# Kernel tuning notes

Hardware: AMD Instinct MI355X
Metric: run time of the kernel (lower is better)

The kernel has to match this reference:

```python
"""One inference step of a hybrid diffusion / flow-matching backbone (DEPTH = 4 interleaved layers).

Layer i uses token mixer (i mod 3): 0 = bidirectional S5 diagonal SSM (+GLU),
1 = chunked gMLP spatial gating, 2 = short gated convolution. Each mixer is followed
by a squared-ReLU MLP. Every sub-layer is pre-RMSNorm with adaLN shift/scale/gate from
SiLU(cond) through a per-layer linear map. Latent tokens are modulated by c (per request)
and context tokens by the learned c_ctx. Context tokens read only context tokens. Latent
S5 scans start from the final context scan state of the same direction. Conv and chunk-MLP
mixers treat context and latent as separate sequences.

Inputs:
  x_prompt      (BATCH, SEQ, D_MODEL)            context tokens of new requests (group i)
  x_sample      (DEC_BATCH, DEC_SEQ, D_MODEL)    noisy latent grid tokens (group ii)
  state_ssm_re  (DEC_BATCH, N_SSM_LAYERS, 2, SSM_GROUPS, SSM_STATE)  cached final context
  state_ssm_im  (same)                            S5 states (real / imag), dir 0 = fwd, 1 = bwd
  c             (DEC_BATCH, D_MODEL)             conditioning vectors of group (ii)
  c_ctx         (D_MODEL,)                       learned context modulation vector
  ... weights.
Outputs (tuple):
  y_prompt      (BATCH, SEQ, D_MODEL)
  y_sample      (DEC_BATCH, DEC_SEQ, D_MODEL)
  new_state_re  (BATCH, N_SSM_LAYERS, 2, SSM_GROUPS, SSM_STATE)
  new_state_im  (BATCH, N_SSM_LAYERS, 2, SSM_GROUPS, SSM_STATE)
"""
import math
import jax, jax.numpy as jnp
from jax import lax

D_MODEL = 1024
BATCH = 32
SEQ = 256
DEPTH = 4
DEC_BATCH = 4
DEC_SEQ = 1024

GRID_W = 64
N_MIXERS = 3
N_SSM_LAYERS = (DEPTH + 2) // 3
N_GMLP_LAYERS = (DEPTH + 1) // 3
N_CONV_LAYERS = DEPTH // 3

SSM_WIDTH = D_MODEL
SSM_GROUP = 16
SSM_GROUPS = SSM_WIDTH // SSM_GROUP
SSM_STATE = 64
N_DIR = 2
DT_MIN = 1e-3
DT_MAX = 1e-1

GMLP_WIDTH = 2 * D_MODEL
GMLP_CHUNK = 128
GMLP_GROUP_DIM = 128
GMLP_GROUPS = GMLP_WIDTH // GMLP_GROUP_DIM

CONV_WIDTH = 3
FFN_HIDDEN = 4 * D_MODEL
N_MOD = 6
EPS = 1e-6


def rms_norm(x, g):
    xf = x.astype(jnp.float32)
    y = xf * lax.rsqrt(jnp.mean(xf * xf, axis=-1, keepdims=True) + EPS)
    return (y * g.astype(jnp.float32)).astype(x.dtype)


def layer_norm_plain(x):
    xf = x.astype(jnp.float32)
    mu = jnp.mean(xf, axis=-1, keepdims=True)
    xc = xf - mu
    return (xc * lax.rsqrt(jnp.mean(xc * xc, axis=-1, keepdims=True) + EPS)).astype(x.dtype)


def adaln(cond, w, b):
    m = jax.nn.silu(cond) @ w + b
    return jnp.split(m[:, None, :], N_MOD, axis=-1)


def modulate(h, shift, scale):
    return h * (1.0 + scale) + shift


def grid_pos_embed(n_tokens):
    rows = n_tokens // GRID_W
    t = jnp.arange(rows * GRID_W)
    r = (t // GRID_W).astype(jnp.float32)
    col = (t % GRID_W).astype(jnp.float32)
    quarter = D_MODEL // 4
    freq = 1.0 / (10000.0 ** (jnp.arange(quarter, dtype=jnp.float32) / quarter))
    ar = r[:, None] * freq
    ac = col[:, None] * freq
    return jnp.concatenate([jnp.sin(ar), jnp.cos(ar), jnp.sin(ac), jnp.cos(ac)], axis=-1)


def cmul(ar, ai, br, bi):
    return ar * br - ai * bi, ar * bi + ai * br


def _scan_combine(e1, e2):
    a1r, a1i, b1r, b1i = e1
    a2r, a2i, b2r, b2i = e2
    ar, ai = cmul(a2r, a2i, a1r, a1i)
    br, bi = cmul(a2r, a2i, b1r, b1i)
    return ar, ai, br + b2r, bi + b2i


def zoh(lam_re, lam_im, log_dt, b_re, b_im):
    dt = jnp.exp(log_dt.astype(jnp.float32))[..., None]
    lr = lam_re.astype(jnp.float32)
    li = lam_im.astype(jnp.float32)
    mag = jnp.exp(lr * dt)
    ab_re = mag * jnp.cos(li * dt)
    ab_im = mag * jnp.sin(li * dt)
    den = lr * lr + li * li
    nr, ni = cmul(ab_re - 1.0, ab_im, lr, -li)
    f_re, f_im = nr / den, ni / den
    bb_re, bb_im = cmul(f_re[..., None], f_im[..., None], b_re.astype(jnp.float32), b_im.astype(jnp.float32))
    return ab_re, ab_im, bb_re, bb_im


def ssm_mixer(h, w_in, lam_re, lam_im, log_dt, b_re, b_im, c_re, c_im, d_skip, w_out, h0_re, h0_im):
    """Bidirectional S5 over positions. h (B,L,D). h0 (B,2,G,N) or None (zero start).
    Returns output (B,L,D) and per-direction state sequences (B,L,G,N) re/im."""
    bsz, length, _ = h.shape
    u = (h @ w_in).astype(jnp.float32)
    ug = u.reshape(bsz, length, SSM_GROUPS, SSM_GROUP)
    ab_re, ab_im, bb_re, bb_im = zoh(lam_re, lam_im, log_dt, b_re, b_im)
    bu_re = jnp.einsum('blgp,kgnp->kblgn', ug, bb_re)
    bu_im = jnp.einsum('blgp,kgnp->kblgn', ug, bb_im)
    y = d_skip.astype(jnp.float32) * u
    states = []
    for k, rev in ((0, False), (1, True)):
        a_re = jnp.broadcast_to(ab_re[k][None, None], bu_re[k].shape)
        a_im = jnp.broadcast_to(ab_im[k][None, None], bu_im[k].shape)
        acr, aci, sr, si = lax.associative_scan(_scan_combine, (a_re, a_im, bu_re[k], bu_im[k]), reverse=rev, axis=1)
        if h0_re is not None:
            pr, pim = cmul(acr, aci, h0_re[:, k][:, None].astype(jnp.float32), h0_im[:, k][:, None].astype(jnp.float32))
            sr, si = sr + pr, si + pim
        yk = (jnp.einsum('blgn,gpn->blgp', sr, c_re[k].astype(jnp.float32))
              - jnp.einsum('blgn,gpn->blgp', si, c_im[k].astype(jnp.float32)))
        y = y + yk.reshape(bsz, length, SSM_WIDTH)
        states.append((sr, si))
    z = jax.nn.gelu(y.astype(h.dtype))
    a, g = jnp.split(z @ w_out, 2, axis=-1)
    return a * jax.nn.sigmoid(g), states[0], states[1]


def gmlp_mixer(h, w_in, w_s, b_s, w_out):
    bsz, length, _ = h.shape
    z = jax.nn.gelu(h @ w_in)
    u, v = jnp.split(z, 2, axis=-1)
    v = layer_norm_plain(v)
    vc = v.reshape(bsz, length // GMLP_CHUNK, GMLP_CHUNK, GMLP_GROUPS, GMLP_GROUP_DIM)
    s = jnp.einsum('gpq,bcqgd->bcpgd', w_s, vc) + b_s.T[None, None, :, :, None]
    return (u * s.reshape(bsz, length, GMLP_WIDTH)) @ w_out


def conv_mixer(h, w_in, conv_w, w_out):
    gb, gc, xh = jnp.split(h @ w_in, 3, axis=-1)
    y = lax.conv_general_dilated(gc * xh, conv_w[:, None, :], window_strides=(1,),
                                 padding=((CONV_WIDTH // 2, CONV_WIDTH // 2),),
                                 dimension_numbers=('NWC', 'WIO', 'NWC'),
                                 feature_group_count=D_MODEL)
    return (gb * y) @ w_out


def sqrelu_ffn(h, w1, w2):
    return jnp.square(jax.nn.relu(h @ w1)) @ w2


def setup_inputs(seed: int = 0) -> dict:
    key = jax.random.key(seed)
    ks = jax.random.split(key, 32)
    f32 = jnp.float32

    def nrm(k, shape, scale):
        return jax.random.normal(k, shape, f32) * scale

    n_idx = jnp.arange(SSM_STATE, dtype=f32)
    ssm_shape = (N_SSM_LAYERS, N_DIR, SSM_GROUPS, SSM_STATE)
    return {
        "x_prompt": nrm(ks[0], (BATCH, SEQ, D_MODEL), 1.0),
        "x_sample": nrm(ks[1], (DEC_BATCH, DEC_SEQ, D_MODEL), 1.0),
        "state_ssm_re": nrm(ks[2], (DEC_BATCH, N_SSM_LAYERS, N_DIR, SSM_GROUPS, SSM_STATE), 0.05),
        "state_ssm_im": nrm(ks[3], (DEC_BATCH, N_SSM_LAYERS, N_DIR, SSM_GROUPS, SSM_STATE), 0.05),
        "c": nrm(ks[4], (DEC_BATCH, D_MODEL), 1.0),
        "c_ctx": nrm(ks[5], (D_MODEL,), 1.0),
        "w_mod": nrm(ks[6], (DEPTH, D_MODEL, N_MOD * D_MODEL), 0.5 * D_MODEL ** -0.5),
        "b_mod": nrm(ks[7], (DEPTH, N_MOD * D_MODEL), 0.01),
        "g_mix": 1.0 + nrm(ks[8], (DEPTH, D_MODEL), 0.02),
        "g_ffn": 1.0 + nrm(ks[9], (DEPTH, D_MODEL), 0.02),
        "ffn_w1": nrm(ks[10], (DEPTH, D_MODEL, FFN_HIDDEN), D_MODEL ** -0.5),
        "ffn_w2": nrm(ks[11], (DEPTH, FFN_HIDDEN, D_MODEL), FFN_HIDDEN ** -0.5),
        "ssm_w_in": nrm(ks[12], (N_SSM_LAYERS, D_MODEL, SSM_WIDTH), D_MODEL ** -0.5),
        "ssm_lam_re": -0.5 + nrm(ks[13], ssm_shape, 0.01),
        "ssm_lam_im": math.pi * n_idx + nrm(ks[14], ssm_shape, 0.01),
        "ssm_log_dt": jax.random.uniform(ks[15], (N_SSM_LAYERS, N_DIR, SSM_GROUPS), f32,
                                         minval=math.log(DT_MIN), maxval=math.log(DT_MAX)),
        "ssm_b_re": nrm(ks[16], ssm_shape + (SSM_GROUP,), (2.0 * SSM_GROUP) ** -0.5),
        "ssm_b_im": nrm(ks[17], ssm_shape + (SSM_GROUP,), (2.0 * SSM_GROUP) ** -0.5),
        "ssm_c_re": nrm(ks[18], (N_SSM_LAYERS, N_DIR, SSM_GROUPS, SSM_GROUP, SSM_STATE), (2.0 * SSM_STATE) ** -0.5),
        "ssm_c_im": nrm(ks[19], (N_SSM_LAYERS, N_DIR, SSM_GROUPS, SSM_GROUP, SSM_STATE), (2.0 * SSM_STATE) ** -0.5),
        "ssm_d": nrm(ks[20], (N_SSM_LAYERS, SSM_WIDTH), 1.0),
        "ssm_w_out": nrm(ks[21], (N_SSM_LAYERS, SSM_WIDTH, 2 * D_MODEL), SSM_WIDTH ** -0.5),
        "gmlp_w_in": nrm(ks[22], (N_GMLP_LAYERS, D_MODEL, 2 * GMLP_WIDTH), D_MODEL ** -0.5),
        "gmlp_w_s": nrm(ks[23], (N_GMLP_LAYERS, GMLP_GROUPS, GMLP_CHUNK, GMLP_CHUNK), GMLP_CHUNK ** -0.5),
        "gmlp_b_s": 1.0 + nrm(ks[24], (N_GMLP_LAYERS, GMLP_GROUPS, GMLP_CHUNK), 0.02),
        "gmlp_w_out": nrm(ks[25], (N_GMLP_LAYERS, GMLP_WIDTH, D_MODEL), GMLP_WIDTH ** -0.5),
        "conv_w_in": nrm(ks[26], (N_CONV_LAYERS, D_MODEL, 3 * D_MODEL), D_MODEL ** -0.5),
        "conv_w": nrm(ks[27], (N_CONV_LAYERS, CONV_WIDTH, D_MODEL), CONV_WIDTH ** -0.5),
        "conv_w_out": nrm(ks[28], (N_CONV_LAYERS, D_MODEL, D_MODEL), D_MODEL ** -0.5),
        "g_final": 1.0 + nrm(ks[29], (D_MODEL,), 0.02),
    }


def reference(x_prompt, x_sample, state_ssm_re, state_ssm_im, c, c_ctx, w_mod, b_mod, g_mix, g_ffn,
              ffn_w1, ffn_w2, ssm_w_in, ssm_lam_re, ssm_lam_im, ssm_log_dt, ssm_b_re, ssm_b_im,
              ssm_c_re, ssm_c_im, ssm_d, ssm_w_out, gmlp_w_in, gmlp_w_s, gmlp_b_s, gmlp_w_out,
              conv_w_in, conv_w, conv_w_out, g_final):
    xp = x_prompt
    n_lat = x_sample.shape[1]
    xs = x_sample + grid_pos_embed(n_lat).astype(x_sample.dtype)[None]
    cond_p = c_ctx[None, :]
    new_re, new_im = [], []
    for i in range(DEPTH):
        kind, j = i % N_MIXERS, i // N_MIXERS
        mp = adaln(cond_p, w_mod[i], b_mod[i])
        ms = adaln(c, w_mod[i], b_mod[i])
        hp = modulate(rms_norm(xp, g_mix[i]), mp[0], mp[1])
        hs = modulate(rms_norm(xs, g_mix[i]), ms[0], ms[1])
        if kind == 0:
            sp = (ssm_w_in[j], ssm_lam_re[j], ssm_lam_im[j], ssm_log_dt[j], ssm_b_re[j], ssm_b_im[j],
                  ssm_c_re[j], ssm_c_im[j], ssm_d[j], ssm_w_out[j])
            op, (fr, fi), (br, bi) = ssm_mixer(hp, *sp, None, None)
            os_, _, _ = ssm_mixer(hs, *sp, state_ssm_re[:, j], state_ssm_im[:, j])
            new_re.append(jnp.stack([fr[:, -1], br[:, 0]], axis=1))
            new_im.append(jnp.stack([fi[:, -1], bi[:, 0]], axis=1))
        elif kind == 1:
            op = gmlp_mixer(hp, gmlp_w_in[j], gmlp_w_s[j], gmlp_b_s[j], gmlp_w_out[j])
            os_ = gmlp_mixer(hs, gmlp_w_in[j], gmlp_w_s[j], gmlp_b_s[j], gmlp_w_out[j])
        else:
            op = conv_mixer(hp, conv_w_in[j], conv_w[j], conv_w_out[j])
            os_ = conv_mixer(hs, conv_w_in[j], conv_w[j], conv_w_out[j])
        xp = xp + mp[2] * op.astype(xp.dtype)
        xs = xs + ms[2] * os_.astype(xs.dtype)
        xp = xp + mp[5] * sqrelu_ffn(modulate(rms_norm(xp, g_ffn[i]), mp[3], mp[4]), ffn_w1[i], ffn_w2[i])
        xs = xs + ms[5] * sqrelu_ffn(modulate(rms_norm(xs, g_ffn[i]), ms[3], ms[4]), ffn_w1[i], ffn_w2[i])
    y_prompt = rms_norm(xp, g_final)
    y_sample = rms_norm(xs, g_final)
    return (y_prompt, y_sample, jnp.stack(new_re, axis=1), jnp.stack(new_im, axis=1))
```

## Files before the change

### kernel.hip

```cpp
#include <hip/hip_runtime.h>
#include <cstdio>
#include <cstdint>
#include <hip/hip_cooperative_groups.h>
namespace mk {
namespace cg = cooperative_groups;
#define LAS __attribute__((address_space(3)))
#define GAS __attribute__((address_space(1)))
typedef unsigned short bf16_t;
typedef short bf16x8 __attribute__((ext_vector_type(8)));
typedef short s16x4 __attribute__((ext_vector_type(4)));
typedef float f32x4 __attribute__((ext_vector_type(4)));
typedef float f32x2 __attribute__((ext_vector_type(2)));
typedef unsigned u32x4 __attribute__((ext_vector_type(4)));
typedef unsigned u32x2 __attribute__((ext_vector_type(2)));
typedef _Float16 h16_t;
typedef _Float16 h16x4 __attribute__((ext_vector_type(4)));
typedef _Float16 h16x8 __attribute__((ext_vector_type(8)));
typedef float f32x8 __attribute__((ext_vector_type(8)));

constexpr int D = 1024, M = 12288, MP = 8192, FF = 4096, NCH = 768;
constexpr float EPS = 1e-6f;
constexpr int BM = 256, BK = 64, HALF = 128, HTB = HALF * BK * 2, STAGE_BYTES = 8 * HTB, NXCD = 8, WGM = 8;

typedef __bf16 bf16x2_t __attribute__((ext_vector_type(2)));
__device__ __forceinline__ unsigned cvt_pk_bf16(float lo, float hi) { const f32x2 v = {lo, hi}; const bf16x2_t b = __builtin_convertvector(v, bf16x2_t); return __builtin_bit_cast(unsigned, b); }
__device__ __forceinline__ unsigned f2bf(float f) { unsigned u = __builtin_bit_cast(unsigned, f); return (u + 0x7fffu + ((u >> 16) & 1u)) >> 16; }
__device__ __forceinline__ float bf_lo(unsigned w) { return __uint_as_float(w << 16); }
__device__ __forceinline__ float bf_hi(unsigned w) { return __uint_as_float(w & 0xffff0000u); }
__device__ __forceinline__ float rcp_f(float x) { return __builtin_amdgcn_rcpf(x); }
__device__ __forceinline__ float rsq_f(float x) { return __builtin_amdgcn_rsqf(x); }
__device__ __forceinline__ float gelu_tanh(float x) {
    const float t = x * x * (0.044715f * -2.0f * 0.7978845608028654f * 1.4426950408889634f) + (-2.0f * 0.7978845608028654f * 1.4426950408889634f);
    return x * rcp_f(1.0f + __builtin_amdgcn_exp2f(x * t));
}
__device__ __forceinline__ float sigmoid_f(float x) { return rcp_f(1.0f + __builtin_amdgcn_exp2f(x * -1.4426950408889634f)); }
__device__ __forceinline__ int lane_id() { int r; asm volatile("v_mbcnt_lo_u32_b32 %0, -1, 0\n\tv_mbcnt_hi_u32_b32 %0, -1, %0" : "=v"(r)); return r; }
__device__ __forceinline__ int cond_of_pm(int pm) { return pm < 32 ? 0 : 1 + ((pm - 32) >> 2); }
__device__ __forceinline__ int cond_of_row(int row) { return row < MP ? 0 : 1 + ((row - MP) >> 10); }

__host__ __device__ __forceinline__ int lds_byte(int r, int c) { const int st = (r >> 4) * 2 + (c >> 5), rr = r & 15, cc = c & 31, ob = rr * 64 + cc * 2; return st * 1024 + (ob ^ (((ob >> 9) & 1) << 5)); }
__host__ __device__ __forceinline__ void stage_rc(int b, int& R, int& C) { const int st = b / 1024, sb = b % 1024, swz = sb ^ (((sb >> 9) & 1) << 5); R = (st >> 1) * 16 + swz / 64; C = (st & 1) * 32 + (swz % 64) / 2; }
__host__ __device__ __forceinline__ int perm32(int rho) { const int n = rho >> 4, i = rho & 15; return 8 * (i >> 2) + 4 * n + (i & 3); }

struct Unit { int pm, pn; };
struct Gemm { const GAS char* A; const GAS char* Bt; int K; int lda; int ldb; size_t kstepA, hstepA, tstepA; int mode; };
struct ARowMajor { static __device__ __forceinline__ unsigned voff(int R, int C, int lda) { return (unsigned)(R * lda + C) * 2u; } };
struct AGroupChunk { static __device__ __forceinline__ unsigned voff(int R, int C, int) { return (unsigned)((((C >> 4) * NCH + (R >> 4)) * 256) + (R & 15) * 16 + (C & 15)) * 2u; } };
__device__ inline Gemm gemm_rowmajor(const GAS void* A, int lda, const GAS void* Bt, int ldb, int K) {
    Gemm g; g.A = (const GAS char*)A; g.Bt = (const GAS char*)Bt; g.K = K; g.lda = lda; g.ldb = ldb; g.kstepA = BK * 2; g.hstepA = (size_t)HALF * lda * 2; g.tstepA = 2 * g.hstepA; g.mode = 0; return g; }
__device__ inline Gemm gemm_groupchunk(const GAS void* A, const GAS void* Bt, int ldb, int K) {
    Gemm g; g.A = (const GAS char*)A; g.Bt = (const GAS char*)Bt; g.K = K; g.lda = 0; g.ldb = ldb; g.kstepA = (size_t)4 * NCH * 256 * 2; g.hstepA = 8 * 256 * 2; g.tstepA = 16 * 256 * 2; g.mode = 0; return g; }

struct StaticOrder {
    int nM, nN, nwg, G, c;
    __host__ __device__ void init(int M_, int N_, int G_, int c_) { nM = M_ / BM; nN = N_ / BM; nwg = nM * nN; G = G_; c = c_; }
    __host__ __device__ bool next(int i, Unit& u) const {
        const long L = (long)i * G + c; if (L >= nwg) return false;
        int wgid = (int)L; { const int q = nwg / NXCD, r = nwg % NXCD, xcd = wgid % NXCD, off = wgid / NXCD; wgid = (xcd < r ? xcd * (q + 1) : r * (q + 1) + (xcd - r) * q) + off; }
        const int nig = WGM * nN, gid = wgid / nig, fm = gid * WGM, gsz = (nM - fm) < WGM ? (nM - fm) : WGM;
        u.pm = fm + ((wgid % nig) % gsz); u.pn = (wgid % nig) / gsz; return true;
    }
};
struct SsmOrder {
    int G, c;
    __host__ __device__ bool next(int i, Unit& u) const { const int L = i * G + c; if (L >= 192) return false; u.pm = L; u.pn = L / 3; return true; }
};

template <class Epi, class AL, class Sched>
__device__ __forceinline__ void gemm_phase(LAS unsigned char* lds, const Gemm g, const Sched& S, const Epi& E, int wave_) {
    int tid = wave_ * 64 + lane_id(); asm volatile("" : "+v"(tid));
    const int wid = __builtin_amdgcn_readfirstlane(tid >> 6), lane = tid & 63, wr = wid >> 2, wc = wid & 3, fr = lane & 15, fq = lane >> 4;
    const int K = g.K, nt = K / BK;
    unsigned voffA[2], voffB[2];
#pragma unroll
    for (int i = 0; i < 2; ++i) { int R, C; stage_rc(tid * 16 + i * 8192, R, C); const int Rb = Epi::PERM ? ((R & ~31) + perm32(R & 31)) : R;
        voffA[i] = AL::voff(R, C, g.lda); voffB[i] = (unsigned)(Rb * g.ldb + C) * 2u; }
    const size_t kstepA = g.kstepA, hstepA = g.hstepA, tstepA = g.tstepA;
    const size_t kstepB = (size_t)(BK * 2), hstepB = (size_t)HALF * g.ldb * 2, tstepB = 2 * hstepB;
    const unsigned ldsw = (unsigned)wid * 1024u;
    const int aoff = lds_byte(wr * 64 + fr, fq * 8), boff = lds_byte(wc * 32 + fr, fq * 8);
#define PG8_SA(b, h) (((b) * 2 + (h)) * HTB)
#define PG8_SB(b, h) ((4 + (b) * 2 + (h)) * HTB)
#define PG8_STAGE(bufoff, gbase, voff) do { _Pragma("unroll") for (int _i = 0; _i < 2; ++_i) \
        __builtin_amdgcn_global_load_lds((const GAS unsigned*)((const GAS char*)(gbase) + (voff)[_i]), (LAS unsigned*)(lds + (bufoff) + ldsw + _i * 8192), 16, 0, 0); } while (0)
#define PG8_LDA(dst, b, h) do { _Pragma("unroll") for (int m = 0; m < 4; ++m) _Pragma("unroll") for (int k = 0; k < 2; ++k) dst[m][k] = *(const LAS bf16x8*)(lds + PG8_SA(b, h) + aoff + m * 2048 + k * 1024); } while (0)
#define PG8_LDB(dst, b, h) do { _Pragma("unroll") for (int n = 0; n < 2; ++n) _Pragma("unroll") for (int k = 0; k < 2; ++k) dst[n][k] = *(const LAS bf16x8*)(lds + PG8_SB(b, h) + boff + n * 2048 + k * 1024); } while (0)
#define PG8_MMA(ai, bj, At, Bt) do { __builtin_amdgcn_s_setprio(1); _Pragma("unroll") for (int m = 0; m < 4; ++m) _Pragma("unroll") for (int n = 0; n < 2; ++n) _Pragma("unroll") for (int k = 0; k < 2; ++k) \
        acc[ai][bj][m][n] = __builtin_amdgcn_mfma_f32_16x16x32_bf16(Bt[n][k], At[m][k], acc[ai][bj][m][n], 0, 0, 0); __builtin_amdgcn_s_setprio(0); } while (0)
#define PG8_WAIT_V(n) asm volatile("s_waitcnt vmcnt(" #n ")" ::: "memory")
#define PG8_WAIT_L(n) asm volatile("s_waitcnt lgkmcnt(" #n ")" ::: "memory")
#define PG8_BAR __builtin_amdgcn_s_barrier()
#define PG8_SCHED __builtin_amdgcn_sched_barrier(0)
    Unit cur, nxt; int ui = 0;
    if (!S.next(0, cur)) return;
    f32x4 acc[2][2][4][2];
#pragma unroll
    for (int a = 0; a < 2; ++a)
#pragma unroll
        for (int b = 0; b < 2; ++b)
#pragma unroll
            for (int m = 0; m < 4; ++m)
#pragma unroll
                for (int n = 0; n < 2; ++n) acc[a][b][m][n] = (f32x4){0.f, 0.f, 0.f, 0.f};
    bf16x8 At[4][2], B0[2][2], B1[2][2];
    const GAS char* cA = g.A + (size_t)cur.pm * tstepA; const GAS char* cB = g.Bt + (size_t)cur.pn * tstepB;
    PG8_STAGE(PG8_SB(0, 0), cB, voffB); PG8_STAGE(PG8_SB(0, 1), cB + hstepB, voffB); PG8_STAGE(PG8_SA(0, 0), cA, voffA); PG8_STAGE(PG8_SA(0, 1), cA + hstepA, voffA);
    if (wr == 1) PG8_BAR;
    PG8_WAIT_V(2); PG8_BAR;
    PG8_STAGE(PG8_SB(1, 0), cB + kstepB, voffB); PG8_STAGE(PG8_SA(1, 0), cA + kstepA, voffA); PG8_STAGE(PG8_SB(1, 1), cB + hstepB + kstepB, voffB);
    PG8_WAIT_V(6); PG8_BAR;
    for (;;) {
        const bool has_next = S.next(ui + 1, nxt);
        const GAS char* nA = has_next ? g.A + (size_t)nxt.pm * tstepA : cA; const GAS char* nB = has_next ? g.Bt + (size_t)nxt.pn * tstepB : cB;
        for (int t = 0; t < nt; t += 2) {
            const bool last = (t == nt - 2);
            const GAS char* a1 = cA + (size_t)(t + 1) * kstepA;
            const GAS char* a2 = last ? nA : cA + (size_t)(t + 2) * kstepA; const GAS char* b2 = last ? nB : cB + (size_t)(t + 2) * kstepB;
            const GAS char* a3 = a2 + kstepA; const GAS char* b3 = b2 + kstepB;
            PG8_LDB(B0, 0, 0); PG8_LDB(B1, 0, 1); PG8_SCHED; PG8_LDA(At, 0, 0); PG8_STAGE(PG8_SA(1, 1), a1 + hstepA, voffA);
            PG8_WAIT_V(8); PG8_WAIT_L(0); PG8_BAR; PG8_MMA(0, 0, At, B0); PG8_MMA(0, 1, At, B1); PG8_BAR; PG8_SCHED;
            PG8_LDA(At, 0, 1); PG8_STAGE(PG8_SB(0, 0), b2, voffB); PG8_STAGE(PG8_SB(0, 1), b2 + hstepB, voffB); PG8_STAGE(PG8_SA(0, 0), a2, voffA);
            PG8_WAIT_V(8); PG8_WAIT_L(0); PG8_BAR; PG8_MMA(1, 0, At, B0); PG8_MMA(1, 1, At, B1); PG8_BAR; PG8_SCHED;
            PG8_LDB(B0, 1, 0); PG8_LDB(B1, 1, 1); PG8_SCHED; PG8_LDA(At, 1, 0); PG8_STAGE(PG8_SA(0, 1), a2 + hstepA, voffA);
            PG8_WAIT_V(8); PG8_WAIT_L(0); PG8_BAR; PG8_MMA(0, 0, At, B0); PG8_MMA(0, 1, At, B1); PG8_BAR; PG8_SCHED;
            PG8_LDA(At, 1, 1); PG8_STAGE(PG8_SB(1, 0), b3, voffB); PG8_STAGE(PG8_SB(1, 1), b3 + hstepB, voffB); PG8_STAGE(PG8_SA(1, 0), a3, voffA);
            PG8_WAIT_V(8); PG8_WAIT_L(0); PG8_BAR; PG8_MMA(1, 0, At, B0); PG8_MMA(1, 1, At, B1); PG8_BAR; PG8_SCHED;
        }
        if (wr == 0) PG8_BAR;
        int el_ = lane_id(); asm volatile("" : "+v"(el_));
        const int efr = el_ & 15, efq = el_ >> 4;
#ifdef MK_RANGE
        if constexpr (!Epi::AFTER_DRAIN) { if (g.mode != 1) E(acc, cur, ui, lds, wr, wc, efr, efq); else { asm volatile("" :: "v"(acc[0][0][0][0]), "v"(acc[1][1][3][1])); } }
#else
        if constexpr (!Epi::AFTER_DRAIN) E(acc, cur, ui, lds, wr, wc, efr, efq);
#endif
        if (!has_next) break;
#pragma unroll
        for (int a = 0; a < 2; ++a)
#pragma unroll
            for (int b = 0; b < 2; ++b)
#pragma unroll
                for (int m = 0; m < 4; ++m)
#pragma unroll
                    for (int n = 0; n < 2; ++n) acc[a][b][m][n] = (f32x4){0.f, 0.f, 0.f, 0.f};
        cur = nxt; cA = nA; cB = nB; ++ui;
        if (wr == 1) PG8_BAR;
    }
    PG8_WAIT_V(0);
    PG8_BAR;
    if constexpr (Epi::AFTER_DRAIN) E.fused(acc, cur, wr, wc, fr, fq, lds, tid);
#undef PG8_SA
#undef PG8_SB
#undef PG8_STAGE
#undef PG8_LDA
#undef PG8_LDB
#undef PG8_MMA
#undef PG8_WAIT_V
#undef PG8_WAIT_L
#undef PG8_BAR
#undef PG8_SCHED
}

typedef const f32x4 (&AccRef)[2][2][4][2];

constexpr int PTR_OFF = STAGE_BYTES + 256 + 10240;
__device__ __forceinline__ unsigned long long ldsptr(const LAS unsigned char* lds, int k) { const unsigned long long v = ((const LAS unsigned long long*)(lds + PTR_OFF))[k];
    return ((unsigned long long)(unsigned)__builtin_amdgcn_readfirstlane((int)(unsigned)(v >> 32)) << 32) | (unsigned)__builtin_amdgcn_readfirstlane((int)(unsigned)v); }
__device__ __forceinline__ const GAS float* inp(const LAS unsigned char* lds, int k) { return (const GAS float*)ldsptr(lds, k); }
constexpr int TAB_OFF = STAGE_BYTES + 256, T_RS = TAB_OFF, T_SW = T_RS + 3072, T_GATE = T_SW + 3072, T_GSN = T_GATE + 2048;
template <class Sched> __device__ __forceinline__ void fill_tables_in(LAS unsigned char* lds, const Sched& S, const GAS float* rowss, const GAS float* sw, int swld, int tid) {
    LAS float* trs = (LAS float*)(lds + T_RS); LAS float* tsw = (LAS float*)(lds + T_SW);
#pragma unroll 1
    for (int i = 0; i < 3; ++i) { Unit u; if (!S.next(i, u)) break;
        if (tid < 256) { const GAS f32x4* p = (const GAS f32x4*)(rowss + (size_t)(u.pm * BM + tid) * 32);
            const f32x4 a = ((p[0] + p[1]) + (p[2] + p[3])) + ((p[4] + p[5]) + (p[6] + p[7]));
            trs[i * 256 + tid] = rsq_f(((a[0] + a[1]) + (a[2] + a[3])) * (1.0f / D) + EPS); }
        else tsw[i * 256 + tid - 256] = sw[(unsigned)(cond_of_pm(u.pm) * swld + u.pn * BM + tid - 256)];
    }
    __syncthreads();
}
template <int NCOL, class Sched> __device__ __forceinline__ void fill_tables_res(LAS unsigned char* lds, const Sched& S, const GAS float* gate, const GAS float* gsn, int tid) {
    LAS float* tg = (LAS float*)(lds + T_GATE); LAS float* tn = (LAS float*)(lds + T_GSN);
#pragma unroll 1
    for (int i = 0; i < 2; ++i) { Unit u; if (!S.next(i, u)) break; const int ci = cond_of_pm(u.pm);
        if (tid < NCOL) tg[i * 256 + tid] = gate[(unsigned)(ci * 6144 + u.pn * NCOL + tid)];
        else if (tid >= 256 && tid < 256 + NCOL) tn[i * 256 + tid - 256] = gsn ? gsn[(unsigned)(ci * 1024 + u.pn * NCOL + tid - 256)] : 0.f;
    }
    __syncthreads();
}
__device__ __forceinline__ void load_rstd(const LAS unsigned char* lds, int ui, int wr, int fr, float (&rs)[2][4]) {
    const LAS float* trs = (const LAS float*)(lds + T_RS) + ui * 256 + wr * 64 + fr;
#pragma unroll
    for (int ai = 0; ai < 2; ++ai)
#pragma unroll
        for (int m = 0; m < 4; ++m) rs[ai][m] = trs[ai * HALF + m * 16];
}

template <int ACT, int LDC> struct EpiIn {
    static constexpr bool PERM = true, AFTER_DRAIN = false;
    GAS bf16_t* O; GAS float* vstat;
    __device__ __forceinline__ void operator()(AccRef acc, const Unit& u, int ui, const LAS unsigned char* lds, int wr, int wc, int fr, int fq) const {
        const int row0 = u.pm * BM + wr * 64 + fr, col0 = u.pn * BM + wc * 32 + 8 * fq;
        float rs[2][4]; load_rstd(lds, ui, wr, fr, rs);
        const LAS float* swp = (const LAS float*)(lds + T_SW) + ui * 256 + wc * 32 + 8 * fq;
        const bool stats = ACT == 2 && u.pn >= 8;
#pragma unroll
        for (int bj = 0; bj < 2; ++bj) {
            const f32x4 b0 = *(const LAS f32x4*)(swp + bj * HALF), b1 = *(const LAS f32x4*)(swp + bj * HALF + 4);
#pragma unroll
            for (int ai = 0; ai < 2; ++ai)
#pragma unroll
                for (int m = 0; m < 4; ++m) {
                    const unsigned r = (unsigned)(row0 + ai * HALF + m * 16);
                    f32x4 v0 = acc[ai][bj][m][0] * rs[ai][m] + b0, v1 = acc[ai][bj][m][1] * rs[ai][m] + b1;
                    if (ACT == 1) {
#pragma unroll
                        for (int j = 0; j < 4; ++j) { const float a = fmaxf(v0[j], 0.f), b = fmaxf(v1[j], 0.f); v0[j] = a * a; v1[j] = b * b; } }
                    if (ACT == 2) {
#pragma unroll
                        for (int j = 0; j < 4; ++j) { v0[j] = gelu_tanh(v0[j]); v1[j] = gelu_tanh(v1[j]); } }
                    u32x4 w; w.x = cvt_pk_bf16(v0[0], v0[1]); w.y = cvt_pk_bf16(v0[2], v0[3]); w.z = cvt_pk_bf16(v1[0], v1[1]); w.w = cvt_pk_bf16(v1[2], v1[3]);
                    *(GAS u32x4*)(O + (r * (unsigned)LDC + (unsigned)(col0 + bj * HALF))) = w;
                    if (ACT == 2) { if (stats) {
                        float a = (v0[0] + v0[1]) + (v0[2] + v0[3]) + (v1[0] + v1[1]) + (v1[2] + v1[3]);
                        float b = (v0[0] * v0[0] + v0[1] * v0[1]) + (v0[2] * v0[2] + v0[3] * v0[3]) + (v1[0] * v1[0] + v1[1] * v1[1]) + (v1[2] * v1[2] + v1[3] * v1[3]);
                        a += __shfl_xor(a, 16); a += __shfl_xor(a, 32); b += __shfl_xor(b, 16); b += __shfl_xor(b, 32);
                        if (fq == 0) *(GAS f32x2*)(vstat + (r * 64u + (unsigned)(((u.pn - 8) * 2 + bj) * 4 + wc)) * 2u) = (f32x2){a, b}; } }
                }
        }
    }
};
struct EpiU {
    static constexpr bool PERM = true, AFTER_DRAIN = false;
    GAS bf16_t* UgS;
    __device__ __forceinline__ void operator()(AccRef acc, const Unit& u, int ui, const LAS unsigned char* lds, int wr, int wc, int fr, int fq) const {
        const int col0 = u.pn * BM + wc * 32 + 8 * fq;
        float rs[2][4]; load_rstd(lds, ui, wr, fr, rs);
        const LAS float* swp = (const LAS float*)(lds + T_SW) + ui * 256 + wc * 32 + 8 * fq;
#pragma unroll
        for (int bj = 0; bj < 2; ++bj) {
            const f32x4 b0 = *(const LAS f32x4*)(swp + bj * HALF), b1 = *(const LAS f32x4*)(swp + bj * HALF + 4);
            const int g = (col0 + bj * HALF) >> 4, p0 = (col0 & 15);
#pragma unroll
            for (int ai = 0; ai < 2; ++ai)
#pragma unroll
                for (int m = 0; m < 4; ++m) {
                    const f32x4 v0 = acc[ai][bj][m][0] * rs[ai][m] + b0, v1 = acc[ai][bj][m][1] * rs[ai][m] + b1;
                    u32x4 w; w.x = cvt_pk_bf16(v0[0], v0[1]); w.y = cvt_pk_bf16(v0[2], v0[3]); w.z = cvt_pk_bf16(v1[0], v1[1]); w.w = cvt_pk_bf16(v1[2], v1[3]);
                    const int chunk = u.pm * 16 + ai * 8 + wr * 4 + m;
                    *(GAS u32x4*)(UgS + ((unsigned)(g * NCH + chunk) * 512u + (unsigned)(fr * 16 + p0))) = w;
                }
        }
    }
};
struct EpiScan {
    static constexpr bool PERM = true, AFTER_DRAIN = true;
    GAS bf16_t* UgS; const GAS float* lamT; const GAS float* h0_re; const GAS float* h0_im; GAS float* new_re; GAS float* new_im; int j;
    static __device__ __forceinline__ int lidx(int row, int col) { return row * 128 + ((((col >> 2) ^ row) & 31) << 2) + (col & 3); }
    __device__ __forceinline__ void fused(AccRef acc, const Unit& u, int wr, int wc, int fr, int fq, LAS unsigned char* lds, int tid) const {
        LAS float* T = (LAS float*)lds;
        const int g = u.pn, mt = u.pm - 3 * g, n = tid & 63, slot = __builtin_amdgcn_readfirstlane(tid >> 6);
        const int len = mt < 2 ? 16 : 64, nsq = mt < 2 ? 2 : (slot < 4 ? 1 : 0), sl0 = mt < 2 ? slot * 2 : slot;
#pragma unroll 1
        for (int k = 0; k < 2; ++k) {
#pragma unroll
            for (int ai = 0; ai < 2; ++ai)
#pragma unroll
                for (int m = 0; m < 4; ++m) { const int row = ai * HALF + wr * 64 + m * 16 + fr;
#pragma unroll
                    for (int nn = 0; nn < 2; ++nn) { const int col = wc * 32 + 8 * fq + 4 * nn; *(LAS f32x4*)(T + lidx(row, col)) = k == 0 ? acc[ai][0][m][nn] : acc[ai][1][m][nn]; } }
            __syncthreads();
            const float lr = lamT[(((unsigned)j * 64 + g) * 2 + k) * 128 + 2 * n], li = lamT[(((unsigned)j * 64 + g) * 2 + k) * 128 + 2 * n + 1];
            for (int q = 0; q < nsq; ++q) {
                const int sl = sl0 + q, r0 = sl * len;
                float sr = 0.f, si = 0.f;
                if (mt == 2) { const unsigned o = ((((unsigned)sl * 2 + j) * 2 + k) * 64 + g) * 64 + n; sr = h0_re[o]; si = h0_im[o]; }
                GAS bf16_t* so = UgS + ((size_t)g * NCH + mt * 256) * 512 + 256 + k * 128 + n;
                for (int i = 0; i < len; ++i) {
                    const int row = k == 0 ? r0 + i : r0 + len - 1 - i;
                    so[(unsigned)row * 512u] = (bf16_t)f2bf(sr); so[(unsigned)row * 512u + 64u] = (bf16_t)f2bf(si);
                    const float ar = T[lidx(row, n)], ai2 = T[lidx(row, 64 + n)];
                    const float nr = lr * sr - li * si + ar, ni = lr * si + li * sr + ai2; sr = nr; si = ni;
                }
                if (mt < 2) { const unsigned o = ((((unsigned)(mt * 16 + sl) * 2 + j) * 2 + k) * 64 + g) * 64 + n; new_re[o] = sr; new_im[o] = si; }
            }
            __syncthreads();
        }
    }
};
struct EpiY {
    static constexpr bool PERM = true, AFTER_DRAIN = false;
    GAS bf16_t* Zg;
    __device__ __forceinline__ void operator()(AccRef acc, const Unit& u, int ui, const LAS unsigned char* lds, int wr, int wc, int fr, int fq) const {
        const int row0 = u.pm * BM + wr * 64 + fr, col0 = wc * 32 + 8 * fq;
#pragma unroll
        for (int ai = 0; ai < 2; ++ai)
#pragma unroll
            for (int m = 0; m < 4; ++m) { GAS bf16_t* rp = Zg + (size_t)(row0 + ai * HALF + m * 16) * 256 + col0;
#pragma unroll
                for (int bj = 0; bj < 2; ++bj) { const f32x4 v0 = acc[ai][bj][m][0], v1 = acc[ai][bj][m][1];
                    u32x4 w; w.x = cvt_pk_bf16(gelu_tanh(v0[0]), gelu_tanh(v0[1])); w.y = cvt_pk_bf16(gelu_tanh(v0[2]), gelu_tanh(v0[3]));
                    w.z = cvt_pk_bf16(gelu_tanh(v1[0]), gelu_tanh(v1[1])); w.w = cvt_pk_bf16(gelu_tanh(v1[2]), gelu_tanh(v1[3]));
                    *(GAS u32x4*)(rp + bj * HALF) = w; } }
    }
};
template <bool GATED> struct EpiRes {
    static constexpr bool PERM = true, AFTER_DRAIN = false;
    GAS h16_t* X; GAS bf16_t* XN; GAS float* rowss_next; bool has_next;
    __device__ __forceinline__ void operator()(AccRef acc, const Unit& u, int ui, const LAS unsigned char* lds, int wr, int wc, int fr, int fq) const {
        constexpr int NB = GATED ? 1 : 2;
        const int row0 = u.pm * BM + wr * 64 + fr, col0 = u.pn * (GATED ? HALF : BM) + wc * 32 + 8 * fq;
        const LAS float* tg = (const LAS float*)(lds + T_GATE) + ui * 256 + wc * 32 + 8 * fq; const LAS float* tn = (const LAS float*)(lds + T_GSN) + ui * 256 + wc * 32 + 8 * fq;
        h16x8 xa[4], xb[4];
#define RES_LOAD(dst, b_) do { const int bj_ = (b_) / 2, ai_ = (b_) % 2; _Pragma("unroll") for (int m = 0; m < 4; ++m) \
            dst[m] = *(const GAS h16x8*)(X + ((unsigned)(row0 + ai_ * HALF + m * 16) * (unsigned)D + (unsigned)(col0 + bj_ * HALF))); } while (0)
#define RES_PROC(src, b_) do { const int bj = (b_) / 2, ai = (b_) % 2; \
            const f32x4 g0 = *(const LAS f32x4*)(tg + bj * HALF), g1 = *(const LAS f32x4*)(tg + bj * HALF + 4), n0 = *(const LAS f32x4*)(tn + bj * HALF), n1 = *(const LAS f32x4*)(tn + bj * HALF + 4); \
            _Pragma("unroll") for (int m = 0; m < 4; ++m) { \
                const unsigned r = (unsigned)(row0 + ai * HALF + m * 16), off = r * (unsigned)D + (unsigned)(col0 + bj * HALF); \
                f32x4 v0 = acc[ai][bj][m][0], v1 = acc[ai][bj][m][1]; \
                if (GATED) { const f32x4 q0 = acc[ai][1][m][0], q1 = acc[ai][1][m][1]; \
                    _Pragma("unroll") for (int j = 0; j < 4; ++j) { v0[j] *= sigmoid_f(q0[j]); v1[j] *= sigmoid_f(q1[j]); } } \
                const f32x8 xo = __builtin_convertvector(src[m], f32x8); \
                const f32x4 x0 = (f32x4){xo[0], xo[1], xo[2], xo[3]} + g0 * v0, x1 = (f32x4){xo[4], xo[5], xo[6], xo[7]} + g1 * v1; \
                *(GAS h16x8*)(X + off) = __builtin_convertvector(((f32x8){x0[0], x0[1], x0[2], x0[3], x1[0], x1[1], x1[2], x1[3]}), h16x8); \
                if (has_next) { \
                    float a = (x0[0] * x0[0] + x0[1] * x0[1]) + (x0[2] * x0[2] + x0[3] * x0[3]) + (x1[0] * x1[0] + x1[1] * x1[1]) + (x1[2] * x1[2] + x1[3] * x1[3]); \
                    const f32x4 y0 = x0 * n0, y1 = x1 * n1; \
                    u32x4 w; w.x = cvt_pk_bf16(y0[0], y0[1]); w.y = cvt_pk_bf16(y0[2], y0[3]); w.z = cvt_pk_bf16(y1[0], y1[1]); w.w = cvt_pk_bf16(y1[2], y1[3]); \
                    *(GAS u32x4*)(XN + off) = w; \
                    a += __shfl_xor(a, 16); a += __shfl_xor(a, 32); \
                    if (fq == 0) rowss_next[r * 32u + (unsigned)(GATED ? u.pn * 4 + wc : (u.pn * 2 + bj) * 4 + wc)] = a; } } } while (0)
        h16x8 xc[4], xd[4];
        RES_LOAD(xa, 0); RES_LOAD(xb, 1);
        if (NB > 1) { RES_LOAD(xc, 2); RES_LOAD(xd, 3); }
        RES_PROC(xa, 0); RES_PROC(xb, 1);
        if (NB > 1) { RES_PROC(xc, 2); RES_PROC(xd, 3); }
#undef RES_LOAD
#undef RES_PROC
    }
};

#define XB_TMO      128
#define XB_XCNT(j)  (256  + 64 * (j))
#define XB_XSUB(j)  (1280 + 64 * (j))
#define XB_XGEN(j)  (2304 + 64 * (j))
#define XB_TOP      3328
#define XB_TOPGEN   3392
#define XCD_BAR_WORDS 3456
#define XB_SPIN_CAP (1u << 18)
__device__ __forceinline__ unsigned xb_ld(GAS unsigned* p)              { return __hip_atomic_load(p, __ATOMIC_RELAXED, __HIP_MEMORY_SCOPE_AGENT); }
__device__ __forceinline__ unsigned xb_add(GAS unsigned* p, unsigned v) { return __hip_atomic_fetch_add(p, v, __ATOMIC_RELAXED, __HIP_MEMORY_SCOPE_AGENT); }
__device__ __forceinline__ unsigned xb_xcc_id() { return (unsigned)__builtin_amdgcn_s_getreg((3 << 11) | 20) & 0xFu; }
#define XB_SPIN(cond, bar) do { unsigned _sp = 0; while (cond) { __builtin_amdgcn_s_sleep(1); \
    if ((++_sp & 255u) == 0u) { if (xb_ld(&(bar)[XB_TMO])) break; if (_sp > XB_SPIN_CAP) { (void)xb_add(&(bar)[XB_TMO], 1u); break; } } } } while (0)
struct XcdBarrier { GAS unsigned* bar; unsigned x; volatile LAS unsigned* st; };
__device__ __forceinline__ XcdBarrier xcd_barrier_post(GAS unsigned* bar, volatile LAS unsigned* st) {
    XcdBarrier b; b.bar = bar; b.x = xb_xcc_id(); b.st = st;
    if (threadIdx.x == 0) (void)xb_add(&bar[XB_XCNT(b.x)], 1u);
    return b;
}
__device__ __forceinline__ void xcd_barrier_complete(GAS unsigned* bar, unsigned x, unsigned& nloc, unsigned& nx) {
    const unsigned G = gridDim.x * gridDim.y * gridDim.z;
    unsigned sum, cnt, mine, sp = 0u;
    for (;;) {
        sum = 0u; cnt = 0u;
#pragma unroll 1
        for (unsigned j = 0; j < 16; ++j) { const unsigned c = xb_ld(&bar[XB_XCNT(j)]); sum += c; cnt += (c > 0u) ? 1u : 0u; }
        mine = xb_ld(&bar[XB_XCNT(x)]);
        if (sum == G) break;
        __builtin_amdgcn_s_sleep(1);
        if ((++sp & 255u) == 0u) { if (xb_ld(&bar[XB_TMO])) break; if (sp > XB_SPIN_CAP) { (void)xb_add(&bar[XB_TMO], 1u); break; } }
    }
    nloc = mine > 0u ? mine : 1u; nx = cnt > 0u ? cnt : 1u;
}
__device__ __forceinline__ void xcd_barrier(const XcdBarrier& b, bool leader) {
    asm volatile("s_waitcnt vmcnt(0)" ::: "memory");
    __syncthreads();
    if (leader) {
        GAS unsigned* bar = b.bar; unsigned bx_ = b.x;
        asm volatile("" : "+s"(bar), "+s"(bx_));
        __builtin_amdgcn_s_waitcnt(0);
        unsigned nloc = b.st[0], nx = b.st[1];
        if (nloc == 0u) { xcd_barrier_complete(bar, bx_, nloc, nx); b.st[0] = nloc; b.st[1] = nx; }
        const unsigned old = xb_add(&bar[XB_XSUB(bx_)], 1u);
        const unsigned gen = old / nloc;
        if (old + 1u == (gen + 1u) * nloc) {
            __builtin_amdgcn_fence(__ATOMIC_RELEASE, "agent");
            asm volatile("s_waitcnt vmcnt(0)" ::: "memory");
            const unsigned og = xb_add(&bar[XB_TOP], 1u);
            const unsigned tg = og / nx;
            if (og + 1u == (tg + 1u) * nx) xb_add(&bar[XB_TOPGEN], 1u);
            else XB_SPIN(xb_ld(&bar[XB_TOPGEN]) == tg, bar);
            __builtin_amdgcn_fence(__ATOMIC_ACQUIRE, "agent");
            xb_add(&bar[XB_XGEN(bx_)], 1u);
            asm volatile("s_waitcnt vmcnt(0)" ::: "memory");
        } else {
            XB_SPIN(xb_ld(&bar[XB_XGEN(bx_)]) == gen, bar);
            __builtin_amdgcn_fence(__ATOMIC_ACQUIRE, "agent");
            asm volatile("s_waitcnt vmcnt(0)" ::: "memory");
        }
    }
    __syncthreads();
}

constexpr size_t MiB = 1u << 20;
constexpr size_t WS_CTL = 0, CTL_BYTES = 2 * MiB;
constexpr int CW_BAR = 4096;
constexpr size_t WS_TAB = 2 * MiB;
constexpr size_t TAB_GSA = WS_TAB, TAB_GSB = TAB_GSA + 4 * 5 * 1024 * 4, TAB_SWA = TAB_GSB + 4 * 5 * 1024 * 4, TAB_SWB = TAB_SWA + 4 * 5 * 4096 * 4, TAB_LAMT = TAB_SWB + 4 * 5 * 4096 * 4;
static_assert(TAB_LAMT + 2 * 64 * 2 * 64 * 2 * 4 <= 4 * MiB, "tables");
constexpr size_t WS_W1 = 4 * MiB, WS_W2 = 36 * MiB, WS_SWIN = 68 * MiB, WS_SWOUT = 72 * MiB, WS_GWIN = 80 * MiB, WS_GWOUT = 88 * MiB, WS_GWS = 92 * MiB,
                 WS_CWIN = 93 * MiB, WS_CWOUT = 99 * MiB, WS_BTY = 101 * MiB, WS_BTS = 133 * MiB;
constexpr size_t WS_XN = 149 * MiB;
constexpr size_t WS_R = 173 * MiB;
constexpr size_t WS_R2 = 269 * MiB;
constexpr size_t WS_ROWSS = 317 * MiB;
constexpr size_t WS_VSTAT = 329 * MiB;
constexpr size_t WS_MODS = 335 * MiB;
constexpr size_t WS_X16 = 336 * MiB;
constexpr size_t WS_END = 360 * MiB;

constexpr int LDS_BYTES = 147456;
constexpr int MISC_OFF = STAGE_BYTES;

struct Args { const float* in[30]; float* out; unsigned char* ws; int ph_lo, ph_hi; int mode, pad; };

__device__ __forceinline__ unsigned pk2(float lo, float hi) { return f2bf(lo) | (f2bf(hi) << 16); }
__device__ __forceinline__ float wave_sum(float v) {
#pragma unroll
    for (int o = 1; o < 64; o <<= 1) v += __shfl_xor(v, o);
    return v;
}
template <int MAP> __device__ __forceinline__ int rowmap(int n) {
    if (MAP == 1) { const int half = n >> 10, c = n & 1023; return (c >> 7) * 256 + half * 128 + (c & 127); }
    return n;
}
template <int MAP> __device__ __forceinline__ void transpose_item(const GAS float* W, int K, int N, GAS bf16_t* WT, LAS float* scr, int item, int lane) {
    const int nblk = N / 32, kb = item / nblk, nb = item % nblk, k0 = 64 * kb, n0 = 32 * nb;
    float wv[32];
#pragma unroll
    for (int i = 0; i < 32; ++i) wv[i] = W[(size_t)(k0 + 2 * i + (lane >> 5)) * N + n0 + (lane & 31)];
#pragma unroll
    for (int i = 0; i < 32; ++i) scr[(2 * i + (lane >> 5)) * 33 + (lane & 31)] = wv[i];
    asm volatile("s_waitcnt lgkmcnt(0)" ::: "memory");
    const int c = lane & 7;
#pragma unroll
    for (int j = 0; j < 4; ++j) { const int n = (lane >> 3) + 8 * j; const LAS float* s = scr + (8 * c) * 33 + n;
        u32x4 o; o.x = pk2(s[0 * 33], s[1 * 33]); o.y = pk2(s[2 * 33], s[3 * 33]); o.z = pk2(s[4 * 33], s[5 * 33]); o.w = pk2(s[6 * 33], s[7 * 33]);
        *(GAS u32x4*)(WT + (size_t)rowmap<MAP>(n0 + n) * K + k0 + 8 * c) = o; }
    asm volatile("s_waitcnt lgkmcnt(0)" ::: "memory");
}

__device__ __forceinline__ void ssm_build(const Args& a, int j, int g, int part, LAS unsigned char* lds, GAS unsigned char* ws, int tid) {
#ifdef MK_RANGE
    const int PMODE = a.mode;
#else
    constexpr int PMODE = 0;
#endif
    LAS float* PR = (LAS float*)lds;
    LAS float* PI = PR + 2 * 17 * 64;
    LAS float* BR = PI + 2 * 17 * 64;
    LAS float* BI = BR + 2 * 64 * 16;
    LAS float* CR = BI + 2 * 64 * 16;
    LAS float* CI = CR + 2 * 16 * 64;
    LAS float* WR = CI + 2 * 16 * 64;
    LAS float* WI = WR + 2 * 64 * 16;
    LAS float* KT = WI + 2 * 64 * 16;
    const GAS float* lam_re = inp(lds, 13); const GAS float* lam_im = inp(lds, 14); const GAS float* log_dt = inp(lds, 15);
    const GAS float* b_re = inp(lds, 16); const GAS float* b_im = inp(lds, 17); const GAS float* c_re = inp(lds, 18); const GAS float* c_im = inp(lds, 19); const GAS float* dsk = inp(lds, 20);
    __syncthreads();
    LAS float* FR = WR; LAS float* FI = WR + 128; LAS float* DSK = WR + 256;
    if (tid >= 128 && tid < 144) DSK[tid - 128] = dsk[j * 1024 + g * 16 + tid - 128];
    if (tid < 128) {
        const int k = tid >> 6, n = tid & 63, pidx = (j * 2 + k) * 64 + g;
        const float dt = expf(log_dt[pidx]);
        const float lr = lam_re[pidx * 64 + n], li = lam_im[pidx * 64 + n];
        const float mag = expf(lr * dt); float sn, cs; sincosf(li * dt, &sn, &cs); const float abr = mag * cs, abi = mag * sn;
        const float den = lr * lr + li * li;
        const float nr = (abr - 1.0f) * lr + abi * li, ni = -(abr - 1.0f) * li + abi * lr;
        FR[tid] = nr / den; FI[tid] = ni / den;
    }
#pragma unroll 1
    for (int i = tid; i < 2 * 17 * 64; i += 512) {
        const int k = i / (17 * 64), e = (i >> 6) % 17, n = i & 63, pidx = (j * 2 + k) * 64 + g;
        const float dt = expf(log_dt[pidx]); const float lr = lam_re[pidx * 64 + n], li = lam_im[pidx * 64 + n];
        const float mag = expf((float)e * lr * dt); float sn, cs; sincosf((float)e * (li * dt), &sn, &cs); PR[i] = mag * cs; PI[i] = mag * sn; }
    for (int i = tid; i < 2048; i += 512) { const int k = i >> 10, po = (i >> 6) & 15, n = i & 63; const size_t o = ((size_t)(j * 2 + k) * 64 + g) * 1024 + (i & 1023);
        CR[(k * 64 + n) * 16 + po] = c_re[o]; CI[(k * 64 + n) * 16 + po] = c_im[o]; }
    __syncthreads();
    for (int i = tid; i < 2048; i += 512) { const int kn = i >> 4; const size_t o = ((size_t)(j * 2 + (kn >> 6)) * 64 + g) * 1024 + (i & 1023);
        const float br = b_re[o], bi = b_im[o], fr = FR[kn], fi = FI[kn]; BR[i] = fr * br - fi * bi; BI[i] = fr * bi + fi * br; }
    if (part == 1 && tid < 128) { const int k = tid >> 6, n = tid & 63; GAS float* lamT = (GAS float*)(ws + TAB_LAMT) + (((size_t)j * 64 + g) * 2 + k) * 128;
        lamT[2 * n] = PR[(k * 17 + 16) * 64 + n]; lamT[2 * n + 1] = PI[(k * 17 + 16) * 64 + n]; }
    __syncthreads();
    if (part == 0 && PMODE != 6) {
        const int e = tid >> 5, k = (tid >> 4) & 1, po4 = (tid >> 2) & 3, pi4 = tid & 3;
        float acc[4][4];
#pragma unroll
        for (int x = 0; x < 4; ++x)
#pragma unroll
            for (int y = 0; y < 4; ++y) acc[x][y] = 0.f;
#pragma unroll 2
        for (int n = 0; n < 64; ++n) {
            const float pr = PR[(k * 17 + e) * 64 + n], pim = PI[(k * 17 + e) * 64 + n];
            const f32x4 br = *(const LAS f32x4*)(BR + (k * 64 + n) * 16 + 4 * pi4), bi = *(const LAS f32x4*)(BI + (k * 64 + n) * 16 + 4 * pi4);
            const f32x4 cr = *(const LAS f32x4*)(CR + (k * 64 + n) * 16 + 4 * po4), ci = *(const LAS f32x4*)(CI + (k * 64 + n) * 16 + 4 * po4);
            const f32x4 wr = br * pr - bi * pim, wi = bi * pr + br * pim;
#pragma unroll
            for (int x = 0; x < 4; ++x)
#pragma unroll
                for (int y = 0; y < 4; ++y) acc[x][y] += cr[x] * wr[y] - ci[x] * wi[y];
        }
#pragma unroll
        for (int x = 0; x < 4; ++x) *(LAS f32x4*)(KT + ((k * 16 + e) * 16 + 4 * po4 + x) * 16 + 4 * pi4) = (f32x4){acc[x][0], acc[x][1], acc[x][2], acc[x][3]};
    }
    __syncthreads();
    GAS bf16_t* BtY = (GAS bf16_t*)(ws + WS_BTY) + ((size_t)j * 64 + g) * 256 * 512;
    GAS bf16_t* BtS = (GAS bf16_t*)(ws + WS_BTS) + ((size_t)j * 64 + g) * 256 * 256;
    if (part == 0) {
    if (PMODE != 7)
#pragma unroll 1
    for (int pc = tid; pc < 256 * 32; pc += 512) {
        const int row = pc >> 5, kc = (pc & 31) * 8, t = row >> 4, po = row & 15, s = kc >> 4, pi0 = kc & 15;
        float v[8];
#pragma unroll
        for (int q = 0; q < 8; ++q) { const int pi = pi0 + q; float x = 0.f;
            if (s <= t) x += KT[((0 * 16 + (t - s)) * 16 + po) * 16 + pi];
            if (s >= t) x += KT[((1 * 16 + (s - t)) * 16 + po) * 16 + pi];
            if (s == t && pi == po) x += DSK[po];
            v[q] = x; }
        u32x4 o; o.x = pk2(v[0], v[1]); o.y = pk2(v[2], v[3]); o.z = pk2(v[4], v[5]); o.w = pk2(v[6], v[7]);
        *(GAS u32x4*)(BtY + (size_t)row * 512 + kc) = o;
    }
    if (PMODE != 8)
#pragma unroll 1
    for (int pc = tid; pc < 256 * 32; pc += 512) {
        const int row = pc >> 5, kc = (pc & 31) * 8, t = row >> 4, po = row & 15, k = kc >> 7, ri = (kc >> 6) & 1, n0 = kc & 63;
        const int e = k == 0 ? t + 1 : 16 - t;
        float v[8];
#pragma unroll
        for (int q = 0; q < 8; ++q) { const int n = n0 + q; const float cr = CR[(k * 64 + n) * 16 + po], cim = CI[(k * 64 + n) * 16 + po], pr = PR[(k * 17 + e) * 64 + n], pim = PI[(k * 17 + e) * 64 + n];
            v[q] = ri == 0 ? (cr * pr - cim * pim) : -(cr * pim + cim * pr); }
        u32x4 o; o.x = pk2(v[0], v[1]); o.y = pk2(v[2], v[3]); o.z = pk2(v[4], v[5]); o.w = pk2(v[6], v[7]);
        *(GAS u32x4*)(BtY + (size_t)row * 512 + 256 + kc) = o;
    }
    } else {
    for (int pc = tid; pc < 256 * 32; pc += 512) {
        const int row = pc >> 5, kc = (pc & 31) * 8, k = row >> 7, ri = (row >> 6) & 1, n = row & 63, s = kc >> 4, pi0 = kc & 15;
        const int e = k == 0 ? 15 - s : s;
        const float pr = PR[(k * 17 + e) * 64 + n], pim = PI[(k * 17 + e) * 64 + n];
        float v[8];
#pragma unroll
        for (int q = 0; q < 8; ++q) { const float br = BR[(k * 64 + n) * 16 + pi0 + q], bi = BI[(k * 64 + n) * 16 + pi0 + q]; v[q] = ri == 0 ? (pr * br - pim * bi) : (pr * bi + pim * br); }
        u32x4 o; o.x = pk2(v[0], v[1]); o.y = pk2(v[2], v[3]); o.z = pk2(v[4], v[5]); o.w = pk2(v[6], v[7]);
        *(GAS u32x4*)(BtS + (size_t)row * 256 + kc) = o;
    }
    }
    __syncthreads();
}

__device__ __forceinline__ void mods_task(const Args& a, GAS float* mods, LAS unsigned char* lds, int task, int tid) {
    const int cg = task % 48, l = task / 48, wave = tid >> 6, lane = tid & 63, half = lane >> 5, c4 = lane & 31;
    const GAS float* c = inp(lds, 4); const GAS float* c_ctx = inp(lds, 5); const GAS float* w_mod = inp(lds, 6); const GAS float* b_mod = inp(lds, 7);
    LAS float* sil = (LAS float*)lds;
    LAS float* red = sil + 5 * 1024;
    __syncthreads();
    for (int i = tid; i < 5 * 1024; i += 512) { const int ci = i >> 10, k = i & 1023; const float v = ci == 0 ? c_ctx[k] : c[(ci - 1) * 1024 + k]; sil[i] = v / (1.0f + expf(-v)); }
    __syncthreads();
    const GAS float* w = w_mod + ((size_t)l * 1024 + wave * 128 + half) * 6144 + cg * 128 + c4 * 4;
    f32x4 acc[5];
#pragma unroll
    for (int ci = 0; ci < 5; ++ci) acc[ci] = (f32x4){0.f, 0.f, 0.f, 0.f};
#pragma unroll 1
    for (int b = 0; b < 2; ++b) {
        f32x4 wv[32];
#pragma unroll
        for (int i = 0; i < 32; ++i) wv[i] = *(const GAS f32x4*)(w + (size_t)(b * 64 + 2 * i) * 6144);
#pragma unroll
        for (int i = 0; i < 32; ++i) { const int k = wave * 128 + b * 64 + 2 * i + half;
#pragma unroll
            for (int ci = 0; ci < 5; ++ci) acc[ci] += wv[i] * sil[ci * 1024 + k]; }
    }
#pragma unroll
    for (int ci = 0; ci < 5; ++ci) {
#pragma unroll
        for (int q = 0; q < 4; ++q) acc[ci][q] += __shfl_xor(acc[ci][q], 32);
        if (half == 0) *(LAS f32x4*)(red + (wave * 5 + ci) * 128 + c4 * 4) = acc[ci]; }
    __syncthreads();
    for (int i = tid; i < 5 * 128; i += 512) { const int ci = i >> 7, cc = i & 127; float t = 0.f;
#pragma unroll
        for (int wv2 = 0; wv2 < 8; ++wv2) t += red[(wv2 * 5 + ci) * 128 + cc];
        mods[((size_t)l * 5 + ci) * 6144 + cg * 128 + cc] = t + b_mod[l * 6144 + cg * 128 + cc]; }
}

__device__ __forceinline__ void xinit_row(const LAS unsigned char* lds, GAS h16_t* X, int row, int lane) {
    GAS h16x4* o = (GAS h16x4*)(X + (size_t)row * D) + lane;
    if (row < MP) { const GAS f32x4* s = (const GAS f32x4*)(inp(lds, 0) + (size_t)row * D) + lane;
#pragma unroll
        for (int q = 0; q < 4; ++q) o[64 * q] = __builtin_convertvector(s[64 * q], h16x4);
        return; }
    const GAS f32x4* s = (const GAS f32x4*)(inp(lds, 1) + (size_t)(row - MP) * D) + lane;
    const int t = (row - MP) & 1023; const float rr = (float)(t >> 6), cc = (float)(t & 63);
    float freq[4];
#pragma unroll
    for (int e = 0; e < 4; ++e) freq[e] = expf(-(float)(4 * lane + e) * (9.210340371976184f / 256.0f));
    f32x4 v[4];
#pragma unroll
    for (int q = 0; q < 4; ++q) v[q] = s[64 * q];
#pragma unroll
    for (int e = 0; e < 4; ++e) { float sr, cr, sc, cc2; sincosf(rr * freq[e], &sr, &cr); sincosf(cc * freq[e], &sc, &cc2); v[0][e] += sr; v[1][e] += cr; v[2][e] += sc; v[3][e] += cc2; }
#pragma unroll
    for (int q = 0; q < 4; ++q) o[64 * q] = __builtin_convertvector(v[q], h16x4);
}


__device__ __forceinline__ void sw_job(const GAS float* mods, int l, int sidx, const GAS bf16_t* WT, int N, GAS float* dst, int dld, int wv, int nw, int lane) {
    float sh[5][16];
#pragma unroll
    for (int ci = 0; ci < 5; ++ci) { const GAS float* sp = mods + ((size_t)l * 5 + ci) * 6144 + sidx * 1024 + lane * 16;
#pragma unroll
        for (int q = 0; q < 4; ++q) { const f32x4 v = *(const GAS f32x4*)(sp + 4 * q); sh[ci][4 * q] = v[0]; sh[ci][4 * q + 1] = v[1]; sh[ci][4 * q + 2] = v[2]; sh[ci][4 * q + 3] = v[3]; } }
    for (int r = wv * 8; r < N; r += nw * 8) {
        u32x4 w0[8], w1[8];
#pragma unroll
        for (int nn = 0; nn < 8; ++nn) { w0[nn] = *(const GAS u32x4*)(WT + (size_t)(r + nn) * D + lane * 16); w1[nn] = *(const GAS u32x4*)(WT + (size_t)(r + nn) * D + lane * 16 + 8); }
#pragma unroll
        for (int nn = 0; nn < 8; ++nn) {
            const float wf[16] = {bf_lo(w0[nn].x), bf_hi(w0[nn].x), bf_lo(w0[nn].y), bf_hi(w0[nn].y), bf_lo(w0[nn].z), bf_hi(w0[nn].z), bf_lo(w0[nn].w), bf_hi(w0[nn].w),
                                  bf_lo(w1[nn].x), bf_hi(w1[nn].x), bf_lo(w1[nn].y), bf_hi(w1[nn].y), bf_lo(w1[nn].z), bf_hi(w1[nn].z), bf_lo(w1[nn].w), bf_hi(w1[nn].w)};
#pragma unroll
            for (int ci = 0; ci < 5; ++ci) { float t = 0.f;
#pragma unroll
                for (int q = 0; q < 16; ++q) t += wf[q] * sh[ci][q];
                t = wave_sum(t);
                if (lane == 0) dst[ci * dld + r + nn] = t; }
        }
    }
}
__device__ __forceinline__ void sw_mix_job(GAS unsigned char* ws, const GAS float* mods, int l, int wv, int nw, int lane) {
    GAS float* swA = (GAS float*)(ws + TAB_SWA);
    if (l == 0) sw_job(mods, 0, 0, (const GAS bf16_t*)(ws + WS_SWIN), 1024, swA, 1024, wv, nw, lane);
    else if (l == 1) sw_job(mods, 1, 0, (const GAS bf16_t*)(ws + WS_GWIN), 4096, swA + 1 * 5 * 4096, 4096, wv, nw, lane);
    else if (l == 2) sw_job(mods, 2, 0, (const GAS bf16_t*)(ws + WS_CWIN), 3072, swA + 2 * 5 * 4096, 3072, wv, nw, lane);
    else sw_job(mods, 3, 0, (const GAS bf16_t*)(ws + WS_SWIN) + (size_t)D * D, 1024, swA + 3 * 5 * 4096, 1024, wv, nw, lane);
}
__device__ __forceinline__ void sw_ffn_job(GAS unsigned char* ws, const GAS float* mods, int l, int wv, int nw, int lane) {
    sw_job(mods, l, 3, (const GAS bf16_t*)(ws + WS_W1) + (size_t)l * D * FF, 4096, (GAS float*)(ws + TAB_SWB) + l * 5 * 4096, 4096, wv, nw, lane);
}


constexpr int I_W1 = 2048, I_W2 = 2048, I_SI = 512, I_SO = 1024, I_GI = 2048, I_GO = 1024, I_CI = 1536, I_CO = 512;
constexpr int IT_W1 = 0, IT_W2 = 4 * I_W1, IT_SI = IT_W2 + 4 * I_W2, IT_SO = IT_SI + 2 * I_SI, IT_GI = IT_SO + 2 * I_SO, IT_GO = IT_GI + I_GI, IT_CI = IT_GO + I_GO, IT_CO = IT_CI + I_CI, IT_END = IT_CO + I_CO;
__device__ __forceinline__ void convert_items(const LAS unsigned char* lds, GAS unsigned char* ws, LAS float* scr, int first, int count, int wv, int nw, int lane) {
    for (int it = first + wv; it < first + count; it += nw) {
        int r = it;
        if (r < IT_W2) { const int l = r / I_W1; transpose_item<0>(inp(lds, 10) + (size_t)l * D * FF, D, FF, (GAS bf16_t*)(ws + WS_W1) + (size_t)l * D * FF, scr, r % I_W1, lane); continue; } r -= IT_W2;
        if (r < 4 * I_W2) { const int l = r / I_W2; transpose_item<0>(inp(lds, 11) + (size_t)l * D * FF, FF, D, (GAS bf16_t*)(ws + WS_W2) + (size_t)l * D * FF, scr, r % I_W2, lane); continue; } r -= 4 * I_W2;
        if (r < 2 * I_SI) { const int l = r / I_SI; transpose_item<0>(inp(lds, 12) + (size_t)l * D * D, D, D, (GAS bf16_t*)(ws + WS_SWIN) + (size_t)l * D * D, scr, r % I_SI, lane); continue; } r -= 2 * I_SI;
        if (r < 2 * I_SO) { const int l = r / I_SO; transpose_item<1>(inp(lds, 21) + (size_t)l * D * 2048, D, 2048, (GAS bf16_t*)(ws + WS_SWOUT) + (size_t)l * D * 2048, scr, r % I_SO, lane); continue; } r -= 2 * I_SO;
        if (r < I_GI) { transpose_item<0>(inp(lds, 22), D, 4096, (GAS bf16_t*)(ws + WS_GWIN), scr, r, lane); continue; } r -= I_GI;
        if (r < I_GO) { transpose_item<0>(inp(lds, 25), 2048, D, (GAS bf16_t*)(ws + WS_GWOUT), scr, r, lane); continue; } r -= I_GO;
        if (r < I_CI) { transpose_item<0>(inp(lds, 26), D, 3072, (GAS bf16_t*)(ws + WS_CWIN), scr, r, lane); continue; } r -= I_CI;
        transpose_item<0>(inp(lds, 28), D, D, (GAS bf16_t*)(ws + WS_CWOUT), scr, r, lane);
    }
}
constexpr int NPH = 28;
#ifdef MK_RANGE
#define GMODE(g) g.mode = args.mode
#else
#define GMODE(g)
#endif
#ifndef MK_ALLCG
#define MK_ALLCG 0
#endif
__global__ void __launch_bounds__(512, 2) fwd(Args args) {
    extern __shared__ __attribute__((aligned(16))) unsigned char lds_raw[];
    LAS unsigned char* lds_k = (LAS unsigned char*)lds_raw;
    volatile LAS unsigned* MISC = (volatile LAS unsigned*)(lds_k + MISC_OFF);
    const int tid = threadIdx.x, lane = tid & 63, wave = __builtin_amdgcn_readfirstlane(tid >> 6);
    const int G = gridDim.x, bx = blockIdx.x;
    GAS unsigned* ctl = (GAS unsigned*)((GAS unsigned char*)args.ws + WS_CTL);
    for (int u = tid; u < 64; u += 512) MISC[u] = 0u;
    if (tid == 0) { LAS unsigned long long* pt = (LAS unsigned long long*)(lds_k + PTR_OFF);
#pragma unroll
        for (int k = 0; k < 30; ++k) pt[k] = (unsigned long long)args.in[k];
        pt[30] = (unsigned long long)args.out; pt[31] = (unsigned long long)args.ws; }
    __syncthreads();
    (void)xcd_barrier_post(ctl + CW_BAR, MISC + 8);
#ifdef MK_RANGE
    const int lo = args.ph_lo, hi = args.ph_hi;
#else
    constexpr int lo = 0, hi = 23;
#endif
    int ph = 0;
#define IN_PH (lo <= ph && ph < hi)
#define SEAM() do { if (IN_PH && ph + 1 < hi) { if (ph == 0 || MK_ALLCG) cg::this_grid().sync(); else { LAS unsigned char* lds_s_ = lds_k; asm volatile("" : "+s"(lds_s_)); XcdBarrier b_; b_.bar = (GAS unsigned*)((GAS unsigned char*)ldsptr(lds_s_, 31) + WS_CTL) + CW_BAR; b_.x = xb_xcc_id(); b_.st = (volatile LAS unsigned*)(lds_s_ + MISC_OFF) + 8; xcd_barrier(b_, wave == 0 && lane_id() == 0); } } ++ph; } while (0)

#define PH_PTRS() LAS unsigned char* lds = lds_k; asm volatile("" : "+s"(lds)); GAS unsigned char* ws = (GAS unsigned char*)ldsptr(lds, 31); asm volatile("" : "+s"(ws)); \
    int tid_o_ = wave * 64 + lane_id(); asm volatile("" : "+v"(tid_o_)); const int tid = tid_o_, lane = tid_o_ & 63; (void)tid; (void)lane; \
    const int vcu = (G % 8 == 0) ? (bx % 8) * (G / 8) + bx / 8 : bx, gw = vcu * 8 + wave, NGW = G * 8; (void)vcu; (void)gw; (void)NGW; \
    GAS h16_t* X = (GAS h16_t*)(ws + WS_X16); GAS bf16_t* XN = (GAS bf16_t*)(ws + WS_XN); GAS float* mods = (GAS float*)(ws + WS_MODS); \
    GAS float* gsA = (GAS float*)(ws + TAB_GSA); GAS float* gsB = (GAS float*)(ws + TAB_GSB); GAS float* swA = (GAS float*)(ws + TAB_SWA); GAS float* swB = (GAS float*)(ws + TAB_SWB); \
    GAS float* rowss = (GAS float*)(ws + WS_ROWSS); GAS float* vstat = (GAS float*)(ws + WS_VSTAT); \
    GAS bf16_t* Hb = (GAS bf16_t*)(ws + WS_R); GAS bf16_t* UgS = (GAS bf16_t*)(ws + WS_R); GAS float* Sloc = (GAS float*)(ws + WS_R + 48 * MiB); GAS bf16_t* Zg = (GAS bf16_t*)(ws + WS_R + 48 * MiB); GAS bf16_t* A2 = (GAS bf16_t*)(ws + WS_R2); \
    (void)X; (void)XN; (void)mods; (void)gsA; (void)gsB; (void)swA; (void)swB; (void)rowss; (void)vstat; (void)Hb; (void)UgS; (void)Sloc; (void)Zg; (void)A2;
#define PH_LAYER() const GAS float* rs_mix = rowss + (size_t)(2 * layer) * M * 32; GAS float* rs_ffn = rowss + (size_t)(2 * layer + 1) * M * 32; GAS float* rs_next = rowss + (size_t)((2 * layer + 2) & 7) * M * 32; \
    const GAS float* modl = mods + (size_t)layer * 5 * 6144; (void)rs_mix; (void)rs_ffn; (void)rs_next; (void)modl;

#define SIDE_IDS() const int swv = (bx - 192) * 8 + wave, snw = (G - 192) * 8; LAS float* scr = (LAS float*)(lds + wave * 16384); (void)scr; (void)swv; (void)snw
    if (IN_PH) { PH_PTRS();
#ifdef MK_RANGE
        const int pm_ = args.mode;
#else
        constexpr int pm_ = 0;
#endif
        if (bx < 128) { if (pm_ != 2) ssm_build(args, 0, bx & 63, bx >> 6, lds, ws, tid); } else { if (pm_ != 3) for (int t = bx - 128; t < 192; t += 128) mods_task(args, mods, lds, t, tid); }
        __syncthreads();
        if (bx >= 128 && pm_ != 4) { LAS float* scr = (LAS float*)(lds + wave * 16384); const int wv = (bx - 128) * 8 + wave, nw = (G - 128) * 8;
            convert_items(lds, ws, scr, IT_W1, I_W1, wv, nw, lane); convert_items(lds, ws, scr, IT_W2, I_W2, wv, nw, lane);
            convert_items(lds, ws, scr, IT_SI, I_SI, wv, nw, lane); convert_items(lds, ws, scr, IT_SO, I_SO, wv, nw, lane); }
        if (pm_ != 5 && bx >= 64) for (int row = (bx - 64) * 8 + wave; row < M; row += (G - 64) * 8) xinit_row(lds, X, row, lane);
    }
    SEAM();
    if (IN_PH) { PH_PTRS();
        for (int i = gw * 64 + lane; i < 4 * 5 * 1024; i += NGW * 64) { const int l = i / 5120, ci = (i / 1024) % 5, c = i & 1023;
            const GAS float* md = mods + ((size_t)l * 5 + ci) * 6144;
            gsA[i] = inp(lds, 8)[l * 1024 + c] * (1.0f + md[1024 + c]); gsB[i] = inp(lds, 9)[l * 1024 + c] * (1.0f + md[4 * 1024 + c]); }
        sw_mix_job(ws, mods, 0, gw, NGW, lane);
        for (int row = gw; row < M; row += 3 * NGW) {
            const GAS float* gm = inp(lds, 8);
            f32x4 v[3][4];
#pragma unroll
            for (int rr = 0; rr < 3; ++rr)
#pragma unroll
                for (int q = 0; q < 4; ++q) v[rr][q] = __builtin_convertvector(((const GAS h16x4*)(X + (size_t)(row + rr * NGW) * D) + lane)[64 * q], f32x4);
#pragma unroll
            for (int rr = 0; rr < 3; ++rr) {
                const int r = row + rr * NGW, ci = cond_of_row(r); const GAS float* md = mods + ((size_t)0 * 5 + ci) * 6144;
                float t = 0.f;
#pragma unroll
                for (int q = 0; q < 4; ++q) t += (v[rr][q][0] * v[rr][q][0] + v[rr][q][1] * v[rr][q][1]) + (v[rr][q][2] * v[rr][q][2] + v[rr][q][3] * v[rr][q][3]);
                t = wave_sum(t);
                if (lane < 32) rowss[(size_t)r * 32 + lane] = lane == 0 ? t : 0.f;
                GAS u32x2* o = (GAS u32x2*)(XN + (size_t)r * D) + lane;
#pragma unroll
                for (int q = 0; q < 4; ++q) { const int c = 256 * q + 4 * lane; const f32x4 gg = *(const GAS f32x4*)(gm + c), sc = *(const GAS f32x4*)(md + 1024 + c);
                    const f32x4 y = v[rr][q] * gg * (sc + 1.0f); u32x2 w; w.x = cvt_pk_bf16(y[0], y[1]); w.y = cvt_pk_bf16(y[2], y[3]); o[64 * q] = w; }
            }
        }
    }
    SEAM();
#pragma unroll 1
    for (int layer = 0; layer < 4; ++layer) {
        const int kind = layer % 3, j = layer / 3;
        if (kind == 0) {
            if (IN_PH) { PH_PTRS(); PH_LAYER(); Gemm g = gemm_rowmajor(XN, D, (const GAS bf16_t*)(ws + WS_SWIN) + (size_t)j * D * D, D, D); GMODE(g); StaticOrder S; S.init(M, D, G, bx);
                fill_tables_in(lds, S, rs_mix, swA + layer * 5 * 4096, 1024, tid); EpiU E{UgS}; gemm_phase<EpiU, ARowMajor, StaticOrder>(lds, g, S, E, wave);
                if (bx >= 192) { SIDE_IDS(); sw_ffn_job(ws, mods, layer, swv, snw, lane); if (layer == 0) convert_items(lds, ws, scr, IT_GI, I_GI, swv, snw, lane); } }
            SEAM();
            if (IN_PH) { PH_PTRS(); PH_LAYER(); SsmOrder S{G, bx};
                { Gemm g = gemm_rowmajor(UgS, 512, (const GAS bf16_t*)(ws + WS_BTS) + (size_t)j * 64 * 256 * 256, 256, 256); GMODE(g);
                  EpiScan E{UgS, (const GAS float*)(ws + TAB_LAMT), inp(lds, 2), inp(lds, 3), (GAS float*)ldsptr(lds, 30) + (size_t)M * D, (GAS float*)ldsptr(lds, 30) + (size_t)M * D + 32 * 2 * 2 * 64 * 64, j};
                  gemm_phase<EpiScan, ARowMajor, SsmOrder>(lds, g, S, E, wave); }
                asm volatile("s_waitcnt vmcnt(0)" ::: "memory"); __syncthreads(); __builtin_amdgcn_fence(__ATOMIC_ACQUIRE, "agent"); asm volatile("s_waitcnt vmcnt(0)" ::: "memory"); __syncthreads();
                { Gemm g = gemm_rowmajor(UgS, 512, (const GAS bf16_t*)(ws + WS_BTY) + (size_t)j * 64 * 256 * 512, 512, 512); GMODE(g);
                  EpiY E{Zg}; gemm_phase<EpiY, ARowMajor, SsmOrder>(lds, g, S, E, wave); }
                if (layer == 0 && bx >= 192) { SIDE_IDS(); convert_items(lds, ws, scr, IT_GO, I_GO + I_CI + I_CO, swv, snw, lane);
                    const GAS float* s_ = inp(lds, 23); GAS bf16_t* d_ = (GAS bf16_t*)(ws + WS_GWS);
                    for (int i = (swv * 64 + lane) * 8; i < 16 * 128 * 128; i += snw * 64 * 8) { const f32x4 a0 = *(const GAS f32x4*)(s_ + i), a1 = *(const GAS f32x4*)(s_ + i + 4);
                        u32x4 o; o.x = pk2(a0[0], a0[1]); o.y = pk2(a0[2], a0[3]); o.z = pk2(a1[0], a1[1]); o.w = pk2(a1[2], a1[3]); *(GAS u32x4*)(d_ + i) = o; } } }
            SEAM();
            if (IN_PH) { PH_PTRS(); PH_LAYER(); Gemm g = gemm_groupchunk(Zg, (const GAS bf16_t*)(ws + WS_SWOUT) + (size_t)j * D * 2048, D, D); GMODE(g); StaticOrder S; S.init(M, 2048, G, bx);
                fill_tables_res<128>(lds, S, modl + 2 * 1024, gsB + layer * 5 * 1024, tid); EpiRes<true> E{X, XN, rs_ffn, true}; gemm_phase<EpiRes<true>, AGroupChunk, StaticOrder>(lds, g, S, E, wave); }
            SEAM();
        } else if (kind == 1) {
            if (IN_PH) { PH_PTRS(); PH_LAYER(); Gemm g = gemm_rowmajor(XN, D, (const GAS bf16_t*)(ws + WS_GWIN), D, D); GMODE(g); StaticOrder S; S.init(M, 4096, G, bx);
                fill_tables_in(lds, S, rs_mix, swA + layer * 5 * 4096, 4096, tid); EpiIn<2, 4096> E{Hb, vstat}; gemm_phase<EpiIn<2, 4096>, ARowMajor, StaticOrder>(lds, g, S, E, wave); }
            SEAM();
            if (IN_PH) { PH_PTRS(); PH_LAYER();
                const GAS bf16_t* Wsb = (const GAS bf16_t*)(ws + WS_GWS); const GAS float* b_s = inp(lds, 24);
                constexpr int VST = 288;
                LAS f32x2* mr = (LAS f32x2*)(lds + 128 * VST);
                __syncthreads();
                { int ui = 0;
                  for (int unit = vcu; unit < 96 * 16; unit += G, ++ui) { const int row = tid >> 2, part = tid & 3;
                    const GAS f32x4* p = (const GAS f32x4*)(vstat + (size_t)((unit >> 4) * 128 + row) * 128) + part * 8; float s1 = 0.f, s2 = 0.f;
#pragma unroll
                    for (int q = 0; q < 8; ++q) { const f32x4 v = p[q]; s1 += v[0] + v[2]; s2 += v[1] + v[3]; }
                    s1 += __shfl_xor(s1, 1); s2 += __shfl_xor(s2, 1); s1 += __shfl_xor(s1, 2); s2 += __shfl_xor(s2, 2);
                    const float mu = s1 * (1.0f / 2048.0f), var = s2 * (1.0f / 2048.0f) - mu * mu; if (part == 0) mr[ui * 128 + row] = (f32x2){mu, rsq_f(fmaxf(var, 0.f) + EPS)}; } }
                u32x4 vr[4] = {(u32x4){0u, 0u, 0u, 0u}, (u32x4){0u, 0u, 0u, 0u}, (u32x4){0u, 0u, 0u, 0u}, (u32x4){0u, 0u, 0u, 0u}};
                if (vcu < 96 * 16) {
#pragma unroll
                    for (int i = 0; i < 4; ++i) { const int pc = tid + 512 * i, q = pc >> 4, d8 = pc & 15; vr[i] = *(const GAS u32x4*)(Hb + (size_t)((vcu >> 4) * 128 + q) * 4096 + 2048 + (vcu & 15) * 128 + d8 * 8); } }
                int ui = 0;
                for (int unit = vcu; unit < 96 * 16; unit += G, ++ui) {
                    const int c = unit >> 4, g = unit & 15, row0 = c * 128;
                    __syncthreads();
#pragma unroll
                    for (int i = 0; i < 4; ++i) { const int pc = tid + 512 * i, q = pc >> 4, d8 = pc & 15;
                        const u32x4 w = vr[i];
                        const f32x2 st = mr[ui * 128 + q]; const float mu = st[0], rstd = st[1];
                        u32x4 o; o.x = cvt_pk_bf16((bf_lo(w.x) - mu) * rstd, (bf_hi(w.x) - mu) * rstd); o.y = cvt_pk_bf16((bf_lo(w.y) - mu) * rstd, (bf_hi(w.y) - mu) * rstd);
                        o.z = cvt_pk_bf16((bf_lo(w.z) - mu) * rstd, (bf_hi(w.z) - mu) * rstd); o.w = cvt_pk_bf16((bf_lo(w.w) - mu) * rstd, (bf_hi(w.w) - mu) * rstd);
                        *(LAS u32x4*)(lds + q * VST + d8 * 16) = o; }
                    __syncthreads();
                    if (unit + G < 96 * 16) { const int un = unit + G;
#pragma unroll
                        for (int i = 0; i < 4; ++i) { const int pc = tid + 512 * i, q = pc >> 4, d8 = pc & 15; vr[i] = *(const GAS u32x4*)(Hb + (size_t)((un >> 4) * 128 + q) * 4096 + 2048 + (un & 15) * 128 + d8 * 8); } }
                    f32x4 acc[8];
#pragma unroll
                    for (int nt = 0; nt < 8; ++nt) acc[nt] = (f32x4){0.f, 0.f, 0.f, 0.f};
                    const int fr = lane & 15, fq = lane >> 4;
#pragma unroll
                    for (int kk = 0; kk < 4; ++kk) {
                        const bf16x8 wf = *(const GAS bf16x8*)(Wsb + ((size_t)g * 128 + wave * 16 + fr) * 128 + kk * 32 + fq * 8);
#pragma unroll
                        for (int nt = 0; nt < 8; ++nt) {
                            const LAS unsigned char* p0 = lds + (kk * 32 + fq * 8 + (fr >> 2)) * VST + (nt * 16 + 4 * (fr & 3)) * 2;
                            const s16x4 lo4 = __builtin_bit_cast(s16x4, __builtin_amdgcn_ds_read_tr16_b64_v4i16((LAS s16x4*)p0));
                            const s16x4 hi4 = __builtin_bit_cast(s16x4, __builtin_amdgcn_ds_read_tr16_b64_v4i16((LAS s16x4*)(p0 + 4 * VST)));
                            const bf16x8 vf = {lo4[0], lo4[1], lo4[2], lo4[3], hi4[0], hi4[1], hi4[2], hi4[3]};
                            acc[nt] = __builtin_amdgcn_mfma_f32_16x16x32_bf16(vf, wf, acc[nt], 0, 0, 0);
                        }
                    }
                    const int p = wave * 16 + fr, row = row0 + p; const float bs = b_s[g * 128 + p];
#pragma unroll
                    for (int nt = 0; nt < 8; ++nt) { const int ch = g * 128 + nt * 16 + 4 * fq;
                        const u32x2 uu = *(const GAS u32x2*)(Hb + (size_t)row * 4096 + ch);
                        u32x2 o; o.x = cvt_pk_bf16(bf_lo(uu.x) * (acc[nt][0] + bs), bf_hi(uu.x) * (acc[nt][1] + bs)); o.y = cvt_pk_bf16(bf_lo(uu.y) * (acc[nt][2] + bs), bf_hi(uu.y) * (acc[nt][3] + bs));
                        *(GAS u32x2*)(A2 + (size_t)row * 2048 + ch) = o; }
                }
                __syncthreads();
            }
            SEAM();
            if (IN_PH) { PH_PTRS(); PH_LAYER(); Gemm g = gemm_rowmajor(A2, 2048, (const GAS bf16_t*)(ws + WS_GWOUT), 2048, 2048); GMODE(g); StaticOrder S; S.init(M, D, G, bx);
                fill_tables_res<256>(lds, S, modl + 2 * 1024, gsB + layer * 5 * 1024, tid); EpiRes<false> E{X, XN, rs_ffn, true}; gemm_phase<EpiRes<false>, ARowMajor, StaticOrder>(lds, g, S, E, wave);
                if (bx >= 192) { SIDE_IDS(); sw_ffn_job(ws, mods, 1, swv, snw, lane); convert_items(lds, ws, scr, IT_W1 + 2 * I_W1, I_W1, swv, snw, lane); ssm_build(args, 1, bx - 192, 1, lds, ws, tid); } }
            SEAM();
        } else {
            if (IN_PH) { PH_PTRS(); PH_LAYER(); Gemm g = gemm_rowmajor(XN, D, (const GAS bf16_t*)(ws + WS_CWIN), D, D); GMODE(g); StaticOrder S; S.init(M, 3072, G, bx);
                fill_tables_in(lds, S, rs_mix, swA + layer * 5 * 4096, 3072, tid); EpiIn<0, 3072> E{Hb, nullptr}; gemm_phase<EpiIn<0, 3072>, ARowMajor, StaticOrder>(lds, g, S, E, wave); }
            SEAM();
            if (IN_PH) { PH_PTRS(); PH_LAYER();
                const GAS float* cw = inp(lds, 27);
                for (int it = gw * 64 + lane; it < M * 128; it += NGW * 64) {
                    const int row = it >> 7, c8 = (it & 127) * 8;
                    const int L = row < MP ? 256 : 1024, t = row < MP ? (row & 255) : ((row - MP) & 1023);
                    const GAS bf16_t* pr = Hb + (size_t)row * 3072 + c8;
                    float y[8];
#pragma unroll
                    for (int q = 0; q < 8; ++q) y[q] = 0.f;
#pragma unroll
                    for (int w = 0; w < 3; ++w) { const int tt = t + w - 1; if (tt < 0 || tt >= L) continue;
                        const u32x4 gc = *(const GAS u32x4*)(pr + (ptrdiff_t)(w - 1) * 3072 + 1024), xh = *(const GAS u32x4*)(pr + (ptrdiff_t)(w - 1) * 3072 + 2048);
                        const f32x4 k0 = *(const GAS f32x4*)(cw + w * 1024 + c8), k1 = *(const GAS f32x4*)(cw + w * 1024 + c8 + 4);
                        y[0] += k0[0] * bf_lo(gc.x) * bf_lo(xh.x); y[1] += k0[1] * bf_hi(gc.x) * bf_hi(xh.x); y[2] += k0[2] * bf_lo(gc.y) * bf_lo(xh.y); y[3] += k0[3] * bf_hi(gc.y) * bf_hi(xh.y);
                        y[4] += k1[0] * bf_lo(gc.z) * bf_lo(xh.z); y[5] += k1[1] * bf_hi(gc.z) * bf_hi(xh.z); y[6] += k1[2] * bf_lo(gc.w) * bf_lo(xh.w); y[7] += k1[3] * bf_hi(gc.w) * bf_hi(xh.w); }
                    const u32x4 gb = *(const GAS u32x4*)pr;
                    u32x4 o; o.x = cvt_pk_bf16(bf_lo(gb.x) * y[0], bf_hi(gb.x) * y[1]); o.y = cvt_pk_bf16(bf_lo(gb.y) * y[2], bf_hi(gb.y) * y[3]);
                    o.z = cvt_pk_bf16(bf_lo(gb.z) * y[4], bf_hi(gb.z) * y[5]); o.w = cvt_pk_bf16(bf_lo(gb.w) * y[6], bf_hi(gb.w) * y[7]);
                    *(GAS u32x4*)(A2 + (size_t)row * D + c8) = o;
                }
            }
            SEAM();
            if (IN_PH) { PH_PTRS(); PH_LAYER(); Gemm g = gemm_rowmajor(A2, D, (const GAS bf16_t*)(ws + WS_CWOUT), D, D); GMODE(g); StaticOrder S; S.init(M, D, G, bx);
                fill_tables_res<256>(lds, S, modl + 2 * 1024, gsB + layer * 5 * 1024, tid); EpiRes<false> E{X, XN, rs_ffn, true}; gemm_phase<EpiRes<false>, ARowMajor, StaticOrder>(lds, g, S, E, wave); }
            SEAM();
        }
        if (IN_PH) { PH_PTRS(); PH_LAYER(); Gemm g = gemm_rowmajor(XN, D, (const GAS bf16_t*)(ws + WS_W1) + (size_t)layer * D * FF, D, D); GMODE(g); StaticOrder S; S.init(M, FF, G, bx);
            fill_tables_in(lds, S, rs_ffn, swB + layer * 5 * 4096, 4096, tid); EpiIn<1, 4096> E{Hb, nullptr}; gemm_phase<EpiIn<1, 4096>, ARowMajor, StaticOrder>(lds, g, S, E, wave); }
        SEAM();
        if (IN_PH) { PH_PTRS(); PH_LAYER(); Gemm g = gemm_rowmajor(Hb, FF, (const GAS bf16_t*)(ws + WS_W2) + (size_t)layer * D * FF, FF, FF); GMODE(g); StaticOrder S; S.init(M, D, G, bx);
            fill_tables_res<256>(lds, S, modl + 5 * 1024, layer < 3 ? gsA + (layer + 1) * 5 * 1024 : (const GAS float*)nullptr, tid); EpiRes<false> E{X, XN, rs_next, layer < 3}; gemm_phase<EpiRes<false>, ARowMajor, StaticOrder>(lds, g, S, E, wave);
            if (layer < 3 && bx >= 192) { SIDE_IDS();
                if (layer == 0) { convert_items(lds, ws, scr, IT_W1 + 1 * I_W1, I_W1, swv, snw, lane); convert_items(lds, ws, scr, IT_W2 + 1 * I_W2, I_W2, swv, snw, lane); sw_mix_job(ws, mods, 1, swv, snw, lane); }
                else if (layer == 1) { convert_items(lds, ws, scr, IT_W2 + 2 * I_W2, I_W2, swv, snw, lane); convert_items(lds, ws, scr, IT_SI + I_SI, I_SI, swv, snw, lane); convert_items(lds, ws, scr, IT_SO + I_SO, I_SO, swv, snw, lane);
                    sw_mix_job(ws, mods, 2, swv, snw, lane); sw_ffn_job(ws, mods, 2, swv, snw, lane); }
                else { ssm_build(args, 1, bx - 192, 0, lds, ws, tid);
                    convert_items(lds, ws, scr, IT_W1 + 3 * I_W1, I_W1, swv, snw, lane); convert_items(lds, ws, scr, IT_W2 + 3 * I_W2, I_W2, swv, snw, lane); sw_mix_job(ws, mods, 3, swv, snw, lane); } } }
        SEAM();
    }
    if (IN_PH) { PH_PTRS();
        const GAS float* gf = inp(lds, 29);
        GAS float* Y = (GAS float*)ldsptr(lds, 30);
        for (int row = gw; row < M; row += 3 * NGW) {
            f32x4 v[3][4];
#pragma unroll
            for (int rr = 0; rr < 3; ++rr)
#pragma unroll
                for (int q = 0; q < 4; ++q) v[rr][q] = __builtin_convertvector(((const GAS h16x4*)(X + (size_t)(row + rr * NGW) * D) + lane)[64 * q], f32x4);
            f32x4 gq[4];
#pragma unroll
            for (int q = 0; q < 4; ++q) gq[q] = *(const GAS f32x4*)(gf + 256 * q + 4 * lane);
#pragma unroll
            for (int rr = 0; rr < 3; ++rr) { float t = 0.f;
#pragma unroll
                for (int q = 0; q < 4; ++q) t += (v[rr][q][0] * v[rr][q][0] + v[rr][q][1] * v[rr][q][1]) + (v[rr][q][2] * v[rr][q][2] + v[rr][q][3] * v[rr][q][3]);
                t = wave_sum(t); const float r0 = rsq_f(t * (1.0f / D) + EPS);
                GAS f32x4* yr = (GAS f32x4*)(Y + (size_t)(row + rr * NGW) * D) + lane;
#pragma unroll
                for (int q = 0; q < 4; ++q) yr[64 * q] = v[rr][q] * r0 * gq[q]; }
        }
    }
    ++ph;
#undef IN_PH
#undef SEAM
}

static bool launch(void* const* d_in, float* out, unsigned char* ws, int lo, int hi, hipStream_t stream, int mode = 0) {
    static int grid = 0;
    if (grid == 0) {
        int dev = 0, cus = 0, per_cu = 0;
        if (hipGetDevice(&dev) != hipSuccess || hipDeviceGetAttribute(&cus, hipDeviceAttributeMultiprocessorCount, dev) != hipSuccess) { grid = -1; return false; }
        if (hipFuncSetAttribute((const void*)fwd, hipFuncAttributeMaxDynamicSharedMemorySize, LDS_BYTES) != hipSuccess) { fprintf(stderr, "hipFuncSetAttribute failed\n"); grid = -1; return false; }
        if (hipOccupancyMaxActiveBlocksPerMultiprocessor(&per_cu, (const void*)fwd, 512, LDS_BYTES) != hipSuccess || per_cu < 1) { fprintf(stderr, "occupancy query: %d\n", per_cu); (void)hipGetLastError(); per_cu = 1; }
        grid = cus;
    }
    if (grid < 0) return false;
    Args a{};
    for (int i = 0; i < 30; ++i) a.in[i] = (const float*)d_in[i];
    a.out = out; a.ws = ws; a.ph_lo = lo; a.ph_hi = hi; a.mode = mode;
    void* kargs[] = {&a};
    const hipError_t e = hipLaunchCooperativeKernel((const void*)fwd, dim3(grid), dim3(512), kargs, LDS_BYTES, stream);
    if (e != hipSuccess) { fprintf(stderr, "cooperative launch failed: %s (grid %d)\n", hipGetErrorString(e), grid); return false; }
    return true;
}
}
extern "C" void kernel_launch(void* const* d_in, const int* in_sizes, int n_in, void* d_out, int out_size, void* d_ws, size_t ws_size, hipStream_t stream) {
    if (n_in != 30 || ws_size < mk::WS_END) { fprintf(stderr, "kernel_launch: unexpected n_in %d / ws %zu\n", n_in, ws_size); return; }
    (void)hipMemsetAsync((char*)d_ws + mk::WS_CTL, 0, mk::CTL_BYTES, stream);
    mk::launch(d_in, (float*)d_out, (unsigned char*)d_ws, 0, 23, stream);
}
```

Measured before the change: 1.652 ms.

## Assign row panels to XCDs and use XCD-local barriers between owner-local phases

Introduces an owner-based work order that maps fixed 256-row panels to each XCD and rank, so each XCD reads and writes only its own rows across consecutive phases. Between phases whose dependencies stay within those panels, a cheaper XCD-local barrier replaces the grid-wide two-level barrier, with a fallback to the global barrier when the grid is not 256 blocks spread evenly over 8 XCDs. Side jobs such as weight conversion, modulation tables and the SSM build are reassigned to the idle ranks, and a few conversions are moved to different phases. The risks are correctness if a local seam actually carries a cross-XCD dependency, and load imbalance from the fixed panel ownership.

```diff
diff --git a/kernel.hip b/kernel.hip
--- a/kernel.hip
+++ b/kernel.hip
@@ -60,6 +60,11 @@
         const int nig = WGM * nN, gid = wgid / nig, fm = gid * WGM, gsz = (nM - fm) < WGM ? (nM - fm) : WGM;
         u.pm = fm + ((wgid % nig) % gsz); u.pn = (wgid % nig) / gsz; return true;
     }
+};
+__host__ __device__ __forceinline__ int panel_of(int vx, int pl) { return vx < 4 ? (pl < 4 ? 32 + 4 * vx + pl : 2 * vx + (pl - 4)) : 8 + 6 * (vx - 4) + pl; }
+struct OwnerOrder {
+    int nN, vx, rank;
+    __host__ __device__ bool next(int i, Unit& u) const { const int L = i * 32 + rank; if (L >= 6 * nN) return false; u.pm = panel_of(vx, L % 6); u.pn = L / 6; return true; }
 };
 struct SsmOrder {
     int G, c;
@@ -357,16 +362,16 @@
 struct XcdBarrier { GAS unsigned* bar; unsigned x; volatile LAS unsigned* st; };
 __device__ __forceinline__ XcdBarrier xcd_barrier_post(GAS unsigned* bar, volatile LAS unsigned* st) {
     XcdBarrier b; b.bar = bar; b.x = xb_xcc_id(); b.st = st;
-    if (threadIdx.x == 0) (void)xb_add(&bar[XB_XCNT(b.x)], 1u);
+    if (threadIdx.x == 0) st[2] = xb_add(&bar[XB_XCNT(b.x)], 1u);
     return b;
 }
-__device__ __forceinline__ void xcd_barrier_complete(GAS unsigned* bar, unsigned x, unsigned& nloc, unsigned& nx) {
+__device__ __forceinline__ void xcd_barrier_complete(GAS unsigned* bar, unsigned x, unsigned& nloc, unsigned& nx, unsigned& dense, unsigned& uni) {
     const unsigned G = gridDim.x * gridDim.y * gridDim.z;
     unsigned sum, cnt, mine, sp = 0u;
     for (;;) {
-        sum = 0u; cnt = 0u;
+        sum = 0u; cnt = 0u; dense = 0u; uni = 1u;
 #pragma unroll 1
-        for (unsigned j = 0; j < 16; ++j) { const unsigned c = xb_ld(&bar[XB_XCNT(j)]); sum += c; cnt += (c > 0u) ? 1u : 0u; }
+        for (unsigned j = 0; j < 16; ++j) { const unsigned c = xb_ld(&bar[XB_XCNT(j)]); sum += c; cnt += (c > 0u) ? 1u : 0u; dense += (j < x && c > 0u) ? 1u : 0u; uni &= (c == 0u || c == 32u) ? 1u : 0u; }
         mine = xb_ld(&bar[XB_XCNT(x)]);
         if (sum == G) break;
         __builtin_amdgcn_s_sleep(1);
@@ -382,7 +387,8 @@
         asm volatile("" : "+s"(bar), "+s"(bx_));
         __builtin_amdgcn_s_waitcnt(0);
         unsigned nloc = b.st[0], nx = b.st[1];
-        if (nloc == 0u) { xcd_barrier_complete(bar, bx_, nloc, nx); b.st[0] = nloc; b.st[1] = nx; }
+        if (nloc == 0u) { unsigned dense, uni; xcd_barrier_complete(bar, bx_, nloc, nx, dense, uni); b.st[0] = nloc; b.st[1] = nx; b.st[3] = dense;
+            b.st[4] = (nx == 8u && uni != 0u && gridDim.x == 256u) ? 1u : 0u; }
         const unsigned old = xb_add(&bar[XB_XSUB(bx_)], 1u);
         const unsigned gen = old / nloc;
         if (old + 1u == (gen + 1u) * nloc) {
@@ -404,6 +410,24 @@
     __syncthreads();
 }
 
+__device__ __forceinline__ void xcc_barrier(const XcdBarrier& b, bool leader) {
+    asm volatile("s_waitcnt vmcnt(0)" ::: "memory");
+    __syncthreads();
+    if (leader) {
+        GAS unsigned* bar = b.bar; unsigned bx_ = b.x;
+        asm volatile("" : "+s"(bar), "+s"(bx_));
+        __builtin_amdgcn_s_waitcnt(0);
+        const unsigned nloc = b.st[0];
+        const unsigned old = xb_add(&bar[XB_XSUB(bx_)], 1u);
+        const unsigned gen = old / nloc;
+        if (old + 1u == (gen + 1u) * nloc) xb_add(&bar[XB_XGEN(bx_)], 1u);
+        else XB_SPIN(xb_ld(&bar[XB_XGEN(bx_)]) == gen, bar);
+        __builtin_amdgcn_fence(__ATOMIC_ACQUIRE, "agent");
+        asm volatile("s_waitcnt vmcnt(0)" ::: "memory");
+    }
+    __syncthreads();
+}
+
 constexpr size_t MiB = 1u << 20;
 constexpr size_t WS_CTL = 0, CTL_BYTES = 2 * MiB;
 constexpr int CW_BAR = 4096;
@@ -674,6 +698,9 @@
 #ifndef MK_ALLCG
 #define MK_ALLCG 0
 #endif
+#ifndef MK_NOLOCAL
+#define MK_NOLOCAL 0
+#endif
 __global__ void __launch_bounds__(512, 2) fwd(Args args) {
     extern __shared__ __attribute__((aligned(16))) unsigned char lds_raw[];
     LAS unsigned char* lds_k = (LAS unsigned char*)lds_raw;
@@ -695,20 +722,24 @@
 #endif
     int ph = 0;
 #define IN_PH (lo <= ph && ph < hi)
-#define SEAM() do { if (IN_PH && ph + 1 < hi) { if (ph == 0 || MK_ALLCG) cg::this_grid().sync(); else { LAS unsigned char* lds_s_ = lds_k; asm volatile("" : "+s"(lds_s_)); XcdBarrier b_; b_.bar = (GAS unsigned*)((GAS unsigned char*)ldsptr(lds_s_, 31) + WS_CTL) + CW_BAR; b_.x = xb_xcc_id(); b_.st = (volatile LAS unsigned*)(lds_s_ + MISC_OFF) + 8; xcd_barrier(b_, wave == 0 && lane_id() == 0); } } ++ph; } while (0)
+#define SEAM_GLOBAL(p) ((p) <= 3 || (p) == 6 || (p) == 11 || (p) == 16 || (p) == 17 || (p) == 18)
+#define SEAM() do { if (IN_PH && ph + 1 < hi) { if (ph == 0 || MK_ALLCG) cg::this_grid().sync(); else { LAS unsigned char* lds_s_ = lds_k; asm volatile("" : "+s"(lds_s_)); XcdBarrier b_; b_.bar = (GAS unsigned*)((GAS unsigned char*)ldsptr(lds_s_, 31) + WS_CTL) + CW_BAR; b_.x = xb_xcc_id(); b_.st = (volatile LAS unsigned*)(lds_s_ + MISC_OFF) + 8; \
+        const bool ldr_ = wave == 0 && lane_id() == 0; if (SEAM_GLOBAL(ph) || MK_NOLOCAL || b_.st[4] == 0u) xcd_barrier(b_, ldr_); else xcc_barrier(b_, ldr_); } } ++ph; } while (0)
 
 #define PH_PTRS() LAS unsigned char* lds = lds_k; asm volatile("" : "+s"(lds)); GAS unsigned char* ws = (GAS unsigned char*)ldsptr(lds, 31); asm volatile("" : "+s"(ws)); \
     int tid_o_ = wave * 64 + lane_id(); asm volatile("" : "+v"(tid_o_)); const int tid = tid_o_, lane = tid_o_ & 63; (void)tid; (void)lane; \
     const int vcu = (G % 8 == 0) ? (bx % 8) * (G / 8) + bx / 8 : bx, gw = vcu * 8 + wave, NGW = G * 8; (void)vcu; (void)gw; (void)NGW; \
+    const int o_mode = __builtin_amdgcn_readfirstlane((int)((volatile LAS unsigned*)(lds + MISC_OFF))[12]); \
+    const int o_vx = o_mode ? __builtin_amdgcn_readfirstlane((int)((volatile LAS unsigned*)(lds + MISC_OFF))[11]) : (bx & 7), o_rank = o_mode ? __builtin_amdgcn_readfirstlane((int)((volatile LAS unsigned*)(lds + MISC_OFF))[10]) : (bx >> 3); (void)o_vx; (void)o_rank; \
     GAS h16_t* X = (GAS h16_t*)(ws + WS_X16); GAS bf16_t* XN = (GAS bf16_t*)(ws + WS_XN); GAS float* mods = (GAS float*)(ws + WS_MODS); \
     GAS float* gsA = (GAS float*)(ws + TAB_GSA); GAS float* gsB = (GAS float*)(ws + TAB_GSB); GAS float* swA = (GAS float*)(ws + TAB_SWA); GAS float* swB = (GAS float*)(ws + TAB_SWB); \
     GAS float* rowss = (GAS float*)(ws + WS_ROWSS); GAS float* vstat = (GAS float*)(ws + WS_VSTAT); \
-    GAS bf16_t* Hb = (GAS bf16_t*)(ws + WS_R); GAS bf16_t* UgS = (GAS bf16_t*)(ws + WS_R); GAS float* Sloc = (GAS float*)(ws + WS_R + 48 * MiB); GAS bf16_t* Zg = (GAS bf16_t*)(ws + WS_R + 48 * MiB); GAS bf16_t* A2 = (GAS bf16_t*)(ws + WS_R2); \
+    GAS bf16_t* Hb = (GAS bf16_t*)(ws + WS_R); GAS bf16_t* UgS = (GAS bf16_t*)(ws + WS_R); GAS float* Sloc = (GAS float*)(ws + WS_R + 48 * MiB); GAS bf16_t* Zg = (GAS bf16_t*)(ws + WS_R2); GAS bf16_t* A2 = (GAS bf16_t*)(ws + WS_R2); \
     (void)X; (void)XN; (void)mods; (void)gsA; (void)gsB; (void)swA; (void)swB; (void)rowss; (void)vstat; (void)Hb; (void)UgS; (void)Sloc; (void)Zg; (void)A2;
 #define PH_LAYER() const GAS float* rs_mix = rowss + (size_t)(2 * layer) * M * 32; GAS float* rs_ffn = rowss + (size_t)(2 * layer + 1) * M * 32; GAS float* rs_next = rowss + (size_t)((2 * layer + 2) & 7) * M * 32; \
     const GAS float* modl = mods + (size_t)layer * 5 * 6144; (void)rs_mix; (void)rs_ffn; (void)rs_next; (void)modl;
 
-#define SIDE_IDS() const int swv = (bx - 192) * 8 + wave, snw = (G - 192) * 8; LAS float* scr = (LAS float*)(lds + wave * 16384); (void)scr; (void)swv; (void)snw
+#define SIDE_IDS() const int sidle = o_vx * 8 + o_rank - 24, swv = sidle * 8 + wave, snw = 512; (void)sidle; LAS float* scr = (LAS float*)(lds + wave * 16384); (void)scr; (void)swv; (void)snw
     if (IN_PH) { PH_PTRS();
 #ifdef MK_RANGE
         const int pm_ = args.mode;
@@ -755,9 +786,9 @@
     for (int layer = 0; layer < 4; ++layer) {
         const int kind = layer % 3, j = layer / 3;
         if (kind == 0) {
-            if (IN_PH) { PH_PTRS(); PH_LAYER(); Gemm g = gemm_rowmajor(XN, D, (const GAS bf16_t*)(ws + WS_SWIN) + (size_t)j * D * D, D, D); GMODE(g); StaticOrder S; S.init(M, D, G, bx);
-                fill_tables_in(lds, S, rs_mix, swA + layer * 5 * 4096, 1024, tid); EpiU E{UgS}; gemm_phase<EpiU, ARowMajor, StaticOrder>(lds, g, S, E, wave);
-                if (bx >= 192) { SIDE_IDS(); sw_ffn_job(ws, mods, layer, swv, snw, lane); if (layer == 0) convert_items(lds, ws, scr, IT_GI, I_GI, swv, snw, lane); } }
+            if (IN_PH) { PH_PTRS(); PH_LAYER(); Gemm g = gemm_rowmajor(XN, D, (const GAS bf16_t*)(ws + WS_SWIN) + (size_t)j * D * D, D, D); GMODE(g); OwnerOrder S{(D) / BM, o_vx, o_rank};
+                fill_tables_in(lds, S, rs_mix, swA + layer * 5 * 4096, 1024, tid); EpiU E{UgS}; gemm_phase<EpiU, ARowMajor, OwnerOrder>(lds, g, S, E, wave);
+                if (o_rank >= 24) { SIDE_IDS(); sw_ffn_job(ws, mods, layer, swv, snw, lane); if (layer == 0) convert_items(lds, ws, scr, IT_GI, I_GI, swv, snw, lane); } }
             SEAM();
             if (IN_PH) { PH_PTRS(); PH_LAYER(); SsmOrder S{G, bx};
                 { Gemm g = gemm_rowmajor(UgS, 512, (const GAS bf16_t*)(ws + WS_BTS) + (size_t)j * 64 * 256 * 256, 256, 256); GMODE(g);
@@ -766,37 +797,38 @@
                 asm volatile("s_waitcnt vmcnt(0)" ::: "memory"); __syncthreads(); __builtin_amdgcn_fence(__ATOMIC_ACQUIRE, "agent"); asm volatile("s_waitcnt vmcnt(0)" ::: "memory"); __syncthreads();
                 { Gemm g = gemm_rowmajor(UgS, 512, (const GAS bf16_t*)(ws + WS_BTY) + (size_t)j * 64 * 256 * 512, 512, 512); GMODE(g);
                   EpiY E{Zg}; gemm_phase<EpiY, ARowMajor, SsmOrder>(lds, g, S, E, wave); }
-                if (layer == 0 && bx >= 192) { SIDE_IDS(); convert_items(lds, ws, scr, IT_GO, I_GO + I_CI + I_CO, swv, snw, lane);
+                if (layer == 0 && bx >= 192) { const int swv = (bx - 192) * 8 + wave, snw = 512; LAS float* scr = (LAS float*)(lds + wave * 16384); convert_items(lds, ws, scr, IT_GO, I_GO + I_CI + I_CO, swv, snw, lane); convert_items(lds, ws, scr, IT_W1 + 1 * I_W1, I_W1, swv, snw, lane);
                     const GAS float* s_ = inp(lds, 23); GAS bf16_t* d_ = (GAS bf16_t*)(ws + WS_GWS);
                     for (int i = (swv * 64 + lane) * 8; i < 16 * 128 * 128; i += snw * 64 * 8) { const f32x4 a0 = *(const GAS f32x4*)(s_ + i), a1 = *(const GAS f32x4*)(s_ + i + 4);
                         u32x4 o; o.x = pk2(a0[0], a0[1]); o.y = pk2(a0[2], a0[3]); o.z = pk2(a1[0], a1[1]); o.w = pk2(a1[2], a1[3]); *(GAS u32x4*)(d_ + i) = o; } } }
             SEAM();
-            if (IN_PH) { PH_PTRS(); PH_LAYER(); Gemm g = gemm_groupchunk(Zg, (const GAS bf16_t*)(ws + WS_SWOUT) + (size_t)j * D * 2048, D, D); GMODE(g); StaticOrder S; S.init(M, 2048, G, bx);
-                fill_tables_res<128>(lds, S, modl + 2 * 1024, gsB + layer * 5 * 1024, tid); EpiRes<true> E{X, XN, rs_ffn, true}; gemm_phase<EpiRes<true>, AGroupChunk, StaticOrder>(lds, g, S, E, wave); }
+            if (IN_PH) { PH_PTRS(); PH_LAYER(); Gemm g = gemm_groupchunk(Zg, (const GAS bf16_t*)(ws + WS_SWOUT) + (size_t)j * D * 2048, D, D); GMODE(g); OwnerOrder S{(2048) / BM, o_vx, o_rank};
+                fill_tables_res<128>(lds, S, modl + 2 * 1024, gsB + layer * 5 * 1024, tid); EpiRes<true> E{X, XN, rs_ffn, true}; gemm_phase<EpiRes<true>, AGroupChunk, OwnerOrder>(lds, g, S, E, wave); }
             SEAM();
         } else if (kind == 1) {
-            if (IN_PH) { PH_PTRS(); PH_LAYER(); Gemm g = gemm_rowmajor(XN, D, (const GAS bf16_t*)(ws + WS_GWIN), D, D); GMODE(g); StaticOrder S; S.init(M, 4096, G, bx);
-                fill_tables_in(lds, S, rs_mix, swA + layer * 5 * 4096, 4096, tid); EpiIn<2, 4096> E{Hb, vstat}; gemm_phase<EpiIn<2, 4096>, ARowMajor, StaticOrder>(lds, g, S, E, wave); }
+            if (IN_PH) { PH_PTRS(); PH_LAYER(); Gemm g = gemm_rowmajor(XN, D, (const GAS bf16_t*)(ws + WS_GWIN), D, D); GMODE(g); OwnerOrder S{(4096) / BM, o_vx, o_rank};
+                fill_tables_in(lds, S, rs_mix, swA + layer * 5 * 4096, 4096, tid); EpiIn<2, 4096> E{Hb, vstat}; gemm_phase<EpiIn<2, 4096>, ARowMajor, OwnerOrder>(lds, g, S, E, wave); }
             SEAM();
             if (IN_PH) { PH_PTRS(); PH_LAYER();
                 const GAS bf16_t* Wsb = (const GAS bf16_t*)(ws + WS_GWS); const GAS float* b_s = inp(lds, 24);
                 constexpr int VST = 288;
                 LAS f32x2* mr = (LAS f32x2*)(lds + 128 * VST);
                 __syncthreads();
+#define G2_UNIT(L_) (((2 * panel_of(o_vx, ((L_) >> 4) >> 1) + (((L_) >> 4) & 1)) << 4) | ((L_) & 15))
                 { int ui = 0;
-                  for (int unit = vcu; unit < 96 * 16; unit += G, ++ui) { const int row = tid >> 2, part = tid & 3;
+                  for (int L = o_rank; L < 192; L += 32, ++ui) { const int unit = G2_UNIT(L); const int row = tid >> 2, part = tid & 3;
                     const GAS f32x4* p = (const GAS f32x4*)(vstat + (size_t)((unit >> 4) * 128 + row) * 128) + part * 8; float s1 = 0.f, s2 = 0.f;
 #pragma unroll
                     for (int q = 0; q < 8; ++q) { const f32x4 v = p[q]; s1 += v[0] + v[2]; s2 += v[1] + v[3]; }
                     s1 += __shfl_xor(s1, 1); s2 += __shfl_xor(s2, 1); s1 += __shfl_xor(s1, 2); s2 += __shfl_xor(s2, 2);
                     const float mu = s1 * (1.0f / 2048.0f), var = s2 * (1.0f / 2048.0f) - mu * mu; if (part == 0) mr[ui * 128 + row] = (f32x2){mu, rsq_f(fmaxf(var, 0.f) + EPS)}; } }
                 u32x4 vr[4] = {(u32x4){0u, 0u, 0u, 0u}, (u32x4){0u, 0u, 0u, 0u}, (u32x4){0u, 0u, 0u, 0u}, (u32x4){0u, 0u, 0u, 0u}};
-                if (vcu < 96 * 16) {
-#pragma unroll
-                    for (int i = 0; i < 4; ++i) { const int pc = tid + 512 * i, q = pc >> 4, d8 = pc & 15; vr[i] = *(const GAS u32x4*)(Hb + (size_t)((vcu >> 4) * 128 + q) * 4096 + 2048 + (vcu & 15) * 128 + d8 * 8); } }
+                { const int u0 = G2_UNIT(o_rank);
+#pragma unroll
+                    for (int i = 0; i < 4; ++i) { const int pc = tid + 512 * i, q = pc >> 4, d8 = pc & 15; vr[i] = *(const GAS u32x4*)(Hb + (size_t)((u0 >> 4) * 128 + q) * 4096 + 2048 + (u0 & 15) * 128 + d8 * 8); } }
                 int ui = 0;
-                for (int unit = vcu; unit < 96 * 16; unit += G, ++ui) {
-                    const int c = unit >> 4, g = unit & 15, row0 = c * 128;
+                for (int L = o_rank; L < 192; L += 32, ++ui) {
+                    const int unit = G2_UNIT(L); const int c = unit >> 4, g = unit & 15, row0 = c * 128;
                     __syncthreads();
 #pragma unroll
                     for (int i = 0; i < 4; ++i) { const int pc = tid + 512 * i, q = pc >> 4, d8 = pc & 15;
@@ -806,7 +838,7 @@
                         o.z = cvt_pk_bf16((bf_lo(w.z) - mu) * rstd, (bf_hi(w.z) - mu) * rstd); o.w = cvt_pk_bf16((bf_lo(w.w) - mu) * rstd, (bf_hi(w.w) - mu) * rstd);
                         *(LAS u32x4*)(lds + q * VST + d8 * 16) = o; }
                     __syncthreads();
-                    if (unit + G < 96 * 16) { const int un = unit + G;
+                    if (L + 32 < 192) { const int un = G2_UNIT(L + 32);
 #pragma unroll
                         for (int i = 0; i < 4; ++i) { const int pc = tid + 512 * i, q = pc >> 4, d8 = pc & 15; vr[i] = *(const GAS u32x4*)(Hb + (size_t)((un >> 4) * 128 + q) * 4096 + 2048 + (un & 15) * 128 + d8 * 8); } }
                     f32x4 acc[8];
@@ -835,18 +867,18 @@
                 __syncthreads();
             }
             SEAM();
-            if (IN_PH) { PH_PTRS(); PH_LAYER(); Gemm g = gemm_rowmajor(A2, 2048, (const GAS bf16_t*)(ws + WS_GWOUT), 2048, 2048); GMODE(g); StaticOrder S; S.init(M, D, G, bx);
-                fill_tables_res<256>(lds, S, modl + 2 * 1024, gsB + layer * 5 * 1024, tid); EpiRes<false> E{X, XN, rs_ffn, true}; gemm_phase<EpiRes<false>, ARowMajor, StaticOrder>(lds, g, S, E, wave);
-                if (bx >= 192) { SIDE_IDS(); sw_ffn_job(ws, mods, 1, swv, snw, lane); convert_items(lds, ws, scr, IT_W1 + 2 * I_W1, I_W1, swv, snw, lane); ssm_build(args, 1, bx - 192, 1, lds, ws, tid); } }
+            if (IN_PH) { PH_PTRS(); PH_LAYER(); Gemm g = gemm_rowmajor(A2, 2048, (const GAS bf16_t*)(ws + WS_GWOUT), 2048, 2048); GMODE(g); OwnerOrder S{(D) / BM, o_vx, o_rank};
+                fill_tables_res<256>(lds, S, modl + 2 * 1024, gsB + layer * 5 * 1024, tid); EpiRes<false> E{X, XN, rs_ffn, true}; gemm_phase<EpiRes<false>, ARowMajor, OwnerOrder>(lds, g, S, E, wave);
+                if (o_rank >= 24) { SIDE_IDS(); ssm_build(args, 1, sidle, 1, lds, ws, tid); } }
             SEAM();
         } else {
-            if (IN_PH) { PH_PTRS(); PH_LAYER(); Gemm g = gemm_rowmajor(XN, D, (const GAS bf16_t*)(ws + WS_CWIN), D, D); GMODE(g); StaticOrder S; S.init(M, 3072, G, bx);
-                fill_tables_in(lds, S, rs_mix, swA + layer * 5 * 4096, 3072, tid); EpiIn<0, 3072> E{Hb, nullptr}; gemm_phase<EpiIn<0, 3072>, ARowMajor, StaticOrder>(lds, g, S, E, wave); }
+            if (IN_PH) { PH_PTRS(); PH_LAYER(); Gemm g = gemm_rowmajor(XN, D, (const GAS bf16_t*)(ws + WS_CWIN), D, D); GMODE(g); OwnerOrder S{(3072) / BM, o_vx, o_rank};
+                fill_tables_in(lds, S, rs_mix, swA + layer * 5 * 4096, 3072, tid); EpiIn<0, 3072> E{Hb, nullptr}; gemm_phase<EpiIn<0, 3072>, ARowMajor, OwnerOrder>(lds, g, S, E, wave); }
             SEAM();
             if (IN_PH) { PH_PTRS(); PH_LAYER();
                 const GAS float* cw = inp(lds, 27);
-                for (int it = gw * 64 + lane; it < M * 128; it += NGW * 64) {
-                    const int row = it >> 7, c8 = (it & 127) * 8;
+                for (int it = o_rank * 512 + tid; it < 6 * 256 * 128; it += 32 * 512) {
+                    const int row = panel_of(o_vx, it >> 15) * 256 + ((it >> 7) & 255), c8 = (it & 127) * 8;
                     const int L = row < MP ? 256 : 1024, t = row < MP ? (row & 255) : ((row - MP) & 1023);
                     const GAS bf16_t* pr = Hb + (size_t)row * 3072 + c8;
                     float y[8];
@@ -865,32 +897,35 @@
                 }
             }
             SEAM();
-            if (IN_PH) { PH_PTRS(); PH_LAYER(); Gemm g = gemm_rowmajor(A2, D, (const GAS bf16_t*)(ws + WS_CWOUT), D, D); GMODE(g); StaticOrder S; S.init(M, D, G, bx);
-                fill_tables_res<256>(lds, S, modl + 2 * 1024, gsB + layer * 5 * 1024, tid); EpiRes<false> E{X, XN, rs_ffn, true}; gemm_phase<EpiRes<false>, ARowMajor, StaticOrder>(lds, g, S, E, wave); }
+            if (IN_PH) { PH_PTRS(); PH_LAYER(); Gemm g = gemm_rowmajor(A2, D, (const GAS bf16_t*)(ws + WS_CWOUT), D, D); GMODE(g); OwnerOrder S{(D) / BM, o_vx, o_rank};
+                fill_tables_res<256>(lds, S, modl + 2 * 1024, gsB + layer * 5 * 1024, tid); EpiRes<false> E{X, XN, rs_ffn, true}; gemm_phase<EpiRes<false>, ARowMajor, OwnerOrder>(lds, g, S, E, wave); }
             SEAM();
         }
-        if (IN_PH) { PH_PTRS(); PH_LAYER(); Gemm g = gemm_rowmajor(XN, D, (const GAS bf16_t*)(ws + WS_W1) + (size_t)layer * D * FF, D, D); GMODE(g); StaticOrder S; S.init(M, FF, G, bx);
-            fill_tables_in(lds, S, rs_ffn, swB + layer * 5 * 4096, 4096, tid); EpiIn<1, 4096> E{Hb, nullptr}; gemm_phase<EpiIn<1, 4096>, ARowMajor, StaticOrder>(lds, g, S, E, wave); }
+        if (IN_PH) { PH_PTRS(); PH_LAYER(); Gemm g = gemm_rowmajor(XN, D, (const GAS bf16_t*)(ws + WS_W1) + (size_t)layer * D * FF, D, D); GMODE(g); OwnerOrder S{(FF) / BM, o_vx, o_rank};
+            fill_tables_in(lds, S, rs_ffn, swB + layer * 5 * 4096, 4096, tid); EpiIn<1, 4096> E{Hb, nullptr}; gemm_phase<EpiIn<1, 4096>, ARowMajor, OwnerOrder>(lds, g, S, E, wave); }
         SEAM();
-        if (IN_PH) { PH_PTRS(); PH_LAYER(); Gemm g = gemm_rowmajor(Hb, FF, (const GAS bf16_t*)(ws + WS_W2) + (size_t)layer * D * FF, FF, FF); GMODE(g); StaticOrder S; S.init(M, D, G, bx);
-            fill_tables_res<256>(lds, S, modl + 5 * 1024, layer < 3 ? gsA + (layer + 1) * 5 * 1024 : (const GAS float*)nullptr, tid); EpiRes<false> E{X, XN, rs_next, layer < 3}; gemm_phase<EpiRes<false>, ARowMajor, StaticOrder>(lds, g, S, E, wave);
-            if (layer < 3 && bx >= 192) { SIDE_IDS();
-                if (layer == 0) { convert_items(lds, ws, scr, IT_W1 + 1 * I_W1, I_W1, swv, snw, lane); convert_items(lds, ws, scr, IT_W2 + 1 * I_W2, I_W2, swv, snw, lane); sw_mix_job(ws, mods, 1, swv, snw, lane); }
+        if (IN_PH) { PH_PTRS(); PH_LAYER(); Gemm g = gemm_rowmajor(Hb, FF, (const GAS bf16_t*)(ws + WS_W2) + (size_t)layer * D * FF, FF, FF); GMODE(g); OwnerOrder S{(D) / BM, o_vx, o_rank};
+            fill_tables_res<256>(lds, S, modl + 5 * 1024, layer < 3 ? gsA + (layer + 1) * 5 * 1024 : (const GAS float*)nullptr, tid); EpiRes<false> E{X, XN, rs_next, layer < 3}; gemm_phase<EpiRes<false>, ARowMajor, OwnerOrder>(lds, g, S, E, wave);
+            if (layer < 3 && o_rank >= 24) { SIDE_IDS();
+                if (layer == 0) { convert_items(lds, ws, scr, IT_W2 + 1 * I_W2, I_W2, swv, snw, lane); convert_items(lds, ws, scr, IT_W1 + 2 * I_W1, I_W1, swv, snw, lane); sw_mix_job(ws, mods, 1, swv, snw, lane); sw_ffn_job(ws, mods, 1, swv, snw, lane); }
                 else if (layer == 1) { convert_items(lds, ws, scr, IT_W2 + 2 * I_W2, I_W2, swv, snw, lane); convert_items(lds, ws, scr, IT_SI + I_SI, I_SI, swv, snw, lane); convert_items(lds, ws, scr, IT_SO + I_SO, I_SO, swv, snw, lane);
                     sw_mix_job(ws, mods, 2, swv, snw, lane); sw_ffn_job(ws, mods, 2, swv, snw, lane); }
-                else { ssm_build(args, 1, bx - 192, 0, lds, ws, tid);
+                else { ssm_build(args, 1, sidle, 0, lds, ws, tid);
                     convert_items(lds, ws, scr, IT_W1 + 3 * I_W1, I_W1, swv, snw, lane); convert_items(lds, ws, scr, IT_W2 + 3 * I_W2, I_W2, swv, snw, lane); sw_mix_job(ws, mods, 3, swv, snw, lane); } } }
         SEAM();
     }
     if (IN_PH) { PH_PTRS();
         const GAS float* gf = inp(lds, 29);
         GAS float* Y = (GAS float*)ldsptr(lds, 30);
-        for (int row = gw; row < M; row += 3 * NGW) {
+        for (int t3 = 0; t3 < 2; ++t3) {
+            int rws[3];
+#pragma unroll
+            for (int rr = 0; rr < 3; ++rr) { const int rl = o_rank * 8 + wave + 256 * (3 * t3 + rr); rws[rr] = panel_of(o_vx, rl >> 8) * 256 + (rl & 255); }
             f32x4 v[3][4];
 #pragma unroll
             for (int rr = 0; rr < 3; ++rr)
 #pragma unroll
-                for (int q = 0; q < 4; ++q) v[rr][q] = __builtin_convertvector(((const GAS h16x4*)(X + (size_t)(row + rr * NGW) * D) + lane)[64 * q], f32x4);
+                for (int q = 0; q < 4; ++q) v[rr][q] = __builtin_convertvector(((const GAS h16x4*)(X + (size_t)rws[rr] * D) + lane)[64 * q], f32x4);
             f32x4 gq[4];
 #pragma unroll
             for (int q = 0; q < 4; ++q) gq[q] = *(const GAS f32x4*)(gf + 256 * q + 4 * lane);
@@ -899,7 +934,7 @@
 #pragma unroll
                 for (int q = 0; q < 4; ++q) t += (v[rr][q][0] * v[rr][q][0] + v[rr][q][1] * v[rr][q][1]) + (v[rr][q][2] * v[rr][q][2] + v[rr][q][3] * v[rr][q][3]);
                 t = wave_sum(t); const float r0 = rsq_f(t * (1.0f / D) + EPS);
-                GAS f32x4* yr = (GAS f32x4*)(Y + (size_t)(row + rr * NGW) * D) + lane;
+                GAS f32x4* yr = (GAS f32x4*)(Y + (size_t)rws[rr] * D) + lane;
 #pragma unroll
                 for (int q = 0; q < 4; ++q) yr[64 * q] = v[rr][q] * r0 * gq[q]; }
         }
```

Measured after the change: 1.608 ms. -2.7%, faster.
